# Optimization experiments

Hardware: AMD Instinct MI355X
Metric: run time of the kernel (lower is better)

The kernel has to match this reference:

```python
"""Two layers of a hybrid autoregressive decoder trunk with parallel head groups (Hymba-style).

Each layer, with post-LayerNorm DeepNorm residuals x <- LN(alpha*x + f(x)):
  1. half-step SwiGLU FFN (macaron, residual weight 1/2)
  2. token mixing: ONE combined input projection whose columns are partitioned among
     three head groups that all read the same normalised stream:
       A) differential attention (6 heads, two 64-d softmax maps per head, 128-d values, learned lambda, rotary)
       B) gated linear attention (4 heads, dk=64, dv=128, low-rank data-dependent decay, chunked causal scan)
       C) MoBA block-sparse attention (6 heads, 256-key blocks, top-3 past blocks by q.mean(k) + own causal block, rotary)
     head-group outputs are concatenated and passed through ONE output projection
  3. half-step SwiGLU FFN (macaron, residual weight 1/2)
  4. per-layer input embedding: (p[i] @ W_pe) * sigmoid(x @ W_pg)
Inputs: x (BATCH, SEQ, D_MODEL) f32, p (DEPTH, BATCH, SEQ, 256) f32, positions (BATCH, SEQ) int32, weights.
Output: (BATCH, SEQ, D_MODEL).
"""
import math
import jax
import jax.numpy as jnp
from jax import lax
import numpy as np

D_MODEL = 2048
BATCH = 4
SEQ = 2048
DEPTH = 2

HEAD_DIM = 128
N_HEADS = D_MODEL // HEAD_DIM
GLA_HEADS = N_HEADS // 4
DIFF_HEADS = (N_HEADS - GLA_HEADS) // 2
MOBA_HEADS = N_HEADS - GLA_HEADS - DIFF_HEADS
DIFF_QK_DIM = HEAD_DIM // 2
DIFF_Q_BLOCK = 128
GLA_DK = HEAD_DIM // 2
GLA_DV = HEAD_DIM
GLA_GATE_RANK = 16
GLA_TAU = 16.0
GLA_CHUNK = 64
MOBA_BLOCK = 256
MOBA_TOPK = 3
MOBA_Q_CHUNK = 32
ROPE_THETA = 10000.0
D_FF = ((8 * D_MODEL // 3 + 255) // 256) * 256
PLE_DIM = 256
LN_EPS = 1e-5
DEEPNORM_ALPHA = (2 * DEPTH) ** 0.25
DEEPNORM_BETA = (8 * DEPTH) ** -0.25

_IN_WIDTHS = (
    DIFF_HEADS * 2 * DIFF_QK_DIM,
    DIFF_HEADS * 2 * DIFF_QK_DIM,
    DIFF_HEADS * HEAD_DIM,
    GLA_HEADS * GLA_DK,
    GLA_HEADS * GLA_DK,
    GLA_HEADS * GLA_DV,
    GLA_HEADS * GLA_DV,
    GLA_GATE_RANK,
    MOBA_HEADS * HEAD_DIM,
    MOBA_HEADS * HEAD_DIM,
    MOBA_HEADS * HEAD_DIM,
)
D_IN = int(sum(_IN_WIDTHS))
IN_SPLITS = tuple(int(v) for v in np.cumsum(_IN_WIDTHS)[:-1])
MIX_WIDTH = (DIFF_HEADS + GLA_HEADS + MOBA_HEADS) * HEAD_DIM


def layer_norm(x, g, b):
    xf = x.astype(jnp.float32)
    mu = jnp.mean(xf, axis=-1, keepdims=True)
    var = jnp.mean(jnp.square(xf - mu), axis=-1, keepdims=True)
    return ((xf - mu) * lax.rsqrt(var + LN_EPS) * g + b).astype(x.dtype)


def rms_norm(x, g):
    xf = x.astype(jnp.float32)
    return (xf * lax.rsqrt(jnp.mean(xf * xf, axis=-1, keepdims=True) + LN_EPS) * g).astype(x.dtype)


def swiglu(h, w_gate, w_up, w_down):
    return (jax.nn.silu(h @ w_gate) * (h @ w_up)) @ w_down


def to_heads(t, n, d):
    b, s, _ = t.shape
    return t.reshape(b, s, n, d).transpose(0, 2, 1, 3)


def rope(t, positions):
    d = t.shape[-1]
    inv = ROPE_THETA ** (-jnp.arange(0, d, 2, dtype=jnp.float32) / d)
    ang = positions.astype(jnp.float32)[:, None, :, None] * inv
    cos, sin = jnp.cos(ang), jnp.sin(ang)
    tf = t.astype(jnp.float32)
    t1, t2 = tf[..., : d // 2], tf[..., d // 2:]
    return jnp.concatenate([t1 * cos - t2 * sin, t2 * cos + t1 * sin], axis=-1).astype(t.dtype)


def diff_attention(q1, q2, k1, k2, v, lam):
    b, h, s, dqk = q1.shape
    scale = dqk ** -0.5
    key_pos = jnp.arange(s)

    def block(i):
        qs = i * DIFF_Q_BLOCK
        q1b = lax.dynamic_slice_in_dim(q1, qs, DIFF_Q_BLOCK, axis=2)
        q2b = lax.dynamic_slice_in_dim(q2, qs, DIFF_Q_BLOCK, axis=2)
        mask = (qs + jnp.arange(DIFF_Q_BLOCK))[:, None] >= key_pos[None, :]
        s1 = jnp.einsum('bhqd,bhkd->bhqk', q1b, k1).astype(jnp.float32) * scale
        s2 = jnp.einsum('bhqd,bhkd->bhqk', q2b, k2).astype(jnp.float32) * scale
        a1 = jax.nn.softmax(jnp.where(mask, s1, -jnp.inf), axis=-1)
        a2 = jax.nn.softmax(jnp.where(mask, s2, -jnp.inf), axis=-1)
        a = (a1 - lam * a2).astype(v.dtype)
        return jnp.einsum('bhqk,bhkd->bhqd', a, v)

    out = lax.map(block, jnp.arange(s // DIFF_Q_BLOCK))
    return jnp.moveaxis(out, 0, 2).reshape(b, h, s, v.shape[-1])


def gla_chunked(q, k, v, log_a):
    dtype = v.dtype
    q, k, v, log_a = (t.astype(jnp.float32) for t in (q, k, v, log_a))
    b, h, s, dk = q.shape
    dv = v.shape[-1]
    n = s // GLA_CHUNK
    chunk = lambda t: jnp.moveaxis(t.reshape(b, h, n, GLA_CHUNK, t.shape[-1]), 2, 0)
    causal = jnp.tril(jnp.ones((GLA_CHUNK, GLA_CHUNK), dtype=bool))

    def step(state, inp):
        qc, kc, vc, gc = inp
        cum = jnp.cumsum(gc, axis=-2)
        inter = jnp.einsum('bhik,bhkv->bhiv', qc * jnp.exp(cum), state)
        rel = cum[:, :, :, None, :] - cum[:, :, None, :, :]
        decay = jnp.exp(jnp.where(causal[:, :, None], rel, -jnp.inf))
        att = jnp.einsum('bhik,bhjk,bhijk->bhij', qc, kc, decay)
        out = inter + jnp.einsum('bhij,bhjv->bhiv', att, vc)
        last = cum[:, :, -1:, :]
        new_state = jnp.exp(last[:, :, 0, :])[..., None] * state + jnp.einsum(
            'bhjk,bhjv->bhkv', kc * jnp.exp(last - cum), vc)
        return new_state, out

    state0 = jnp.zeros((b, h, dk, dv), jnp.float32)
    _, out = lax.scan(step, state0, (chunk(q), chunk(k), chunk(v), chunk(log_a)))
    return jnp.moveaxis(out, 0, 2).reshape(b, h, s, dv).astype(dtype)


def moba_attention(q, k, v):
    b, h, s, d = q.shape
    scale = d ** -0.5
    nb = -(-s // MOBA_BLOCK)
    pad = nb * MOBA_BLOCK - s
    kp = jnp.pad(k, ((0, 0), (0, 0), (0, pad), (0, 0)))
    vp = jnp.pad(v, ((0, 0), (0, 0), (0, pad), (0, 0)))
    kb = kp.reshape(b, h, nb, MOBA_BLOCK, d)
    vb = vp.reshape(b, h, nb, MOBA_BLOCK, d)
    kmean = jnp.mean(kb.astype(jnp.float32), axis=3)
    kt = min(MOBA_TOPK, nb)
    bi = jnp.arange(b)[:, None, None, None]
    hi = jnp.arange(h)[None, :, None, None]

    def chunk(c):
        qs = c * MOBA_Q_CHUNK
        own = qs // MOBA_BLOCK
        qc = lax.dynamic_slice_in_dim(q, qs, MOBA_Q_CHUNK, axis=2)
        gate = jnp.einsum('bhqd,bhnd->bhqn', qc.astype(jnp.float32), kmean)
        gate = jnp.where(jnp.arange(nb) < own, gate, -jnp.inf)
        _, idx = lax.top_k(gate, kt)
        valid = jnp.repeat(jnp.arange(kt) < own, MOBA_BLOCK)
        ksel = kb[bi, hi, idx]
        vsel = vb[bi, hi, idx]
        s_sel = jnp.einsum('bhqd,bhqrkd->bhqrk', qc, ksel).astype(jnp.float32) * scale
        s_sel = jnp.where(valid, s_sel.reshape(b, h, MOBA_Q_CHUNK, kt * MOBA_BLOCK), -jnp.inf)
        kown = lax.dynamic_slice_in_dim(kp, own * MOBA_BLOCK, MOBA_BLOCK, axis=2)
        vown = lax.dynamic_slice_in_dim(vp, own * MOBA_BLOCK, MOBA_BLOCK, axis=2)
        own_mask = (own * MOBA_BLOCK + jnp.arange(MOBA_BLOCK))[None, :] <= (qs + jnp.arange(MOBA_Q_CHUNK))[:, None]
        s_own = jnp.einsum('bhqd,bhkd->bhqk', qc, kown).astype(jnp.float32) * scale
        s_own = jnp.where(own_mask, s_own, -jnp.inf)
        probs = jax.nn.softmax(jnp.concatenate([s_sel, s_own], axis=-1), axis=-1).astype(v.dtype)
        p_sel = probs[..., : kt * MOBA_BLOCK].reshape(b, h, MOBA_Q_CHUNK, kt, MOBA_BLOCK)
        p_own = probs[..., kt * MOBA_BLOCK:]
        return (jnp.einsum('bhqrk,bhqrkd->bhqd', p_sel, vsel)
                + jnp.einsum('bhqk,bhkd->bhqd', p_own, vown))

    out = lax.map(chunk, jnp.arange(s // MOBA_Q_CHUNK))
    return jnp.moveaxis(out, 0, 2).reshape(b, h, s, d)


def token_mix(h, positions, w_in, w_out, diff_lambda, diff_norm_g, gla_gate_up, gla_gate_b,
              gla_norm_g, layer):
    b, s, _ = h.shape
    proj = h @ w_in
    dq, dk, dv, gq, gk, gv, gr, gg, mq, mk, mv = jnp.split(proj, IN_SPLITS, axis=-1)

    lam_init = 0.8 - 0.6 * math.exp(-0.3 * layer)
    lf = diff_lambda.astype(jnp.float32)
    lam = jnp.exp(jnp.sum(lf[0] * lf[1])) - jnp.exp(jnp.sum(lf[2] * lf[3])) + lam_init
    dq = dq.reshape(b, s, DIFF_HEADS, 2, DIFF_QK_DIM).transpose(0, 2, 3, 1, 4)
    dk = dk.reshape(b, s, DIFF_HEADS, 2, DIFF_QK_DIM).transpose(0, 2, 3, 1, 4)
    q1, q2 = rope(dq[:, :, 0], positions), rope(dq[:, :, 1], positions)
    k1, k2 = rope(dk[:, :, 0], positions), rope(dk[:, :, 1], positions)
    o_diff = diff_attention(q1, q2, k1, k2, to_heads(dv, DIFF_HEADS, HEAD_DIM), lam)
    o_diff = rms_norm(o_diff.transpose(0, 2, 1, 3), diff_norm_g) * (1.0 - lam_init)
    o_diff = o_diff.reshape(b, s, DIFF_HEADS * HEAD_DIM)

    log_a = jax.nn.log_sigmoid(gg @ gla_gate_up + gla_gate_b) / GLA_TAU
    o_gla = gla_chunked(to_heads(gq, GLA_HEADS, GLA_DK) * (GLA_DK ** -0.5),
                        to_heads(gk, GLA_HEADS, GLA_DK),
                        to_heads(gv, GLA_HEADS, GLA_DV),
                        to_heads(log_a, GLA_HEADS, GLA_DK))
    o_gla = rms_norm(o_gla.transpose(0, 2, 1, 3), gla_norm_g).reshape(b, s, GLA_HEADS * GLA_DV)
    o_gla = o_gla * jax.nn.silu(gr)

    o_moba = moba_attention(rope(to_heads(mq, MOBA_HEADS, HEAD_DIM), positions),
                            rope(to_heads(mk, MOBA_HEADS, HEAD_DIM), positions),
                            to_heads(mv, MOBA_HEADS, HEAD_DIM))
    o_moba = o_moba.transpose(0, 2, 1, 3).reshape(b, s, MOBA_HEADS * HEAD_DIM)

    return jnp.concatenate([o_diff, o_gla, o_moba], axis=-1) @ w_out


def setup_inputs(seed: int = 0) -> dict:
    key = jax.random.key(seed)
    ks = jax.random.split(key, 21)
    nrm = lambda k, shape, scale: jax.random.normal(k, shape, jnp.float32) * scale
    beta = DEEPNORM_BETA
    return {
        "x": nrm(ks[0], (BATCH, SEQ, D_MODEL), 1.0),
        "p": nrm(ks[1], (DEPTH, BATCH, SEQ, PLE_DIM), 1.0),
        "positions": jnp.broadcast_to(jnp.arange(SEQ, dtype=jnp.int32)[None, :], (BATCH, SEQ)),
        "w_in": nrm(ks[2], (DEPTH, D_MODEL, D_IN), D_MODEL ** -0.5),
        "w_out": nrm(ks[3], (DEPTH, MIX_WIDTH, D_MODEL), beta * MIX_WIDTH ** -0.5),
        "diff_lambda": nrm(ks[4], (DEPTH, 4, DIFF_QK_DIM), 0.1),
        "diff_norm_g": 1.0 + nrm(ks[5], (DEPTH, HEAD_DIM), 0.02),
        "gla_gate_up": nrm(ks[6], (DEPTH, GLA_GATE_RANK, GLA_HEADS * GLA_DK), GLA_GATE_RANK ** -0.5),
        "gla_gate_b": nrm(ks[7], (DEPTH, GLA_HEADS * GLA_DK), 0.1),
        "gla_norm_g": 1.0 + nrm(ks[8], (DEPTH, GLA_DV), 0.02),
        "ffn1_gate": nrm(ks[9], (DEPTH, D_MODEL, D_FF), D_MODEL ** -0.5),
        "ffn1_up": nrm(ks[10], (DEPTH, D_MODEL, D_FF), D_MODEL ** -0.5),
        "ffn1_down": nrm(ks[11], (DEPTH, D_FF, D_MODEL), beta * D_FF ** -0.5),
        "ffn2_gate": nrm(ks[12], (DEPTH, D_MODEL, D_FF), D_MODEL ** -0.5),
        "ffn2_up": nrm(ks[13], (DEPTH, D_MODEL, D_FF), D_MODEL ** -0.5),
        "ffn2_down": nrm(ks[14], (DEPTH, D_FF, D_MODEL), beta * D_FF ** -0.5),
        "w_pe": nrm(ks[15], (DEPTH, PLE_DIM, D_MODEL), beta * PLE_DIM ** -0.5),
        "w_pg": nrm(ks[16], (DEPTH, D_MODEL, D_MODEL), D_MODEL ** -0.5),
        "ln_g": 1.0 + nrm(ks[17], (DEPTH, 4, D_MODEL), 0.02),
        "ln_b": nrm(ks[18], (DEPTH, 4, D_MODEL), 0.02),
    }


def reference(x, p, positions, w_in, w_out, diff_lambda, diff_norm_g, gla_gate_up, gla_gate_b,
              gla_norm_g, ffn1_gate, ffn1_up, ffn1_down, ffn2_gate, ffn2_up, ffn2_down,
              w_pe, w_pg, ln_g, ln_b):
    a = DEEPNORM_ALPHA
    for i in range(DEPTH):
        x = layer_norm(a * x + 0.5 * swiglu(x, ffn1_gate[i], ffn1_up[i], ffn1_down[i]), ln_g[i, 0], ln_b[i, 0])
        x = layer_norm(a * x + token_mix(x, positions, w_in[i], w_out[i], diff_lambda[i], diff_norm_g[i],
                                         gla_gate_up[i], gla_gate_b[i], gla_norm_g[i], i),
                       ln_g[i, 1], ln_b[i, 1])
        x = layer_norm(a * x + 0.5 * swiglu(x, ffn2_gate[i], ffn2_up[i], ffn2_down[i]), ln_g[i, 2], ln_b[i, 2])
        e = (p[i] @ w_pe[i]) * jax.nn.sigmoid(x @ w_pg[i])
        x = layer_norm(a * x + e, ln_g[i, 3], ln_b[i, 3])
    return x
```

## Files before the change

### kernel.hip

```cpp
#include <hip/hip_runtime.h>
#include <hip/hip_cooperative_groups.h>
#include <cstdio>
#include <cstdint>
namespace cg = cooperative_groups;

#define LAS __attribute__((address_space(3)))
typedef unsigned short bf16_t;
typedef short bf16x8 __attribute__((ext_vector_type(8)));
typedef float f32x2 __attribute__((ext_vector_type(2)));
typedef float f32x4 __attribute__((ext_vector_type(4)));
typedef float f32x16 __attribute__((ext_vector_type(16)));
typedef unsigned u32x2 __attribute__((ext_vector_type(2)));
typedef unsigned u32x4 __attribute__((ext_vector_type(4)));

constexpr int NB = 4, SEQ = 2048, DM = 2048, MTOK = NB * SEQ, FF = 5632, DIN = 6160, PLE = 256, DEPTH = 2;
constexpr int PROJW = 4096;
constexpr int C_DQ = 0, C_DK = 768, C_MQ = 1536, C_MK = 2304, C_GQ = 3072, C_GK = 3328, C_GR = 3584;
constexpr int W_DQ = 0, W_DK = 768, W_DV = 1536, W_GQ = 2304, W_GK = 2560, W_GV = 2816, W_GR = 3328, W_GG = 3840, W_MQ = 3856, W_MK = 4624, W_MV = 5392;
constexpr float LN_EPS = 1e-5f;
constexpr float ALPHA = 1.4142135623730951f;
constexpr float LOG2E = 1.4426950408889634f;
constexpr float NEG_BIG = -1.0e30f;

constexpr size_t MiB = 1u << 20;
constexpr size_t WL_GU1 = 0, WL_D1 = 44 * MiB, WL_IN = 66 * MiB, WL_V = 82 * MiB, WL_OUT = 90 * MiB, WL_GU2 = 98 * MiB, WL_D2 = 142 * MiB, WL_PE = 164 * MiB, WL_PG = 165 * MiB, WL_GG = 173 * MiB, WL_SIZE = 174 * MiB;
constexpr size_t WS_CTL = 0;
constexpr size_t WS_W = 1 * MiB;
constexpr size_t WS_X = WS_W + 2 * WL_SIZE;
constexpr size_t WS_XB = WS_X + 64 * MiB;
constexpr size_t WS_H = WS_XB + 32 * MiB;
constexpr size_t WS_PROJ = WS_H + 88 * MiB;
constexpr size_t WS_VT = WS_PROJ + 64 * MiB;
constexpr size_t WS_MIX = WS_VT + 32 * MiB;
constexpr size_t WS_PB = WS_MIX + 32 * MiB;
constexpr size_t WS_R128 = WS_PB + 8 * MiB;
constexpr size_t WS_R64 = WS_R128 + 4 * MiB;
constexpr size_t WS_GG = WS_R64 + 2 * MiB;
constexpr size_t WS_QT = WS_GG + 1 * MiB;
constexpr size_t WS_KT = WS_QT + 4 * MiB;
constexpr size_t WS_KTT = WS_KT + 4 * MiB;
constexpr size_t WS_EL = WS_KTT + 4 * MiB;
constexpr size_t WS_KM = WS_EL + 1 * MiB;
constexpr size_t WS_OI = WS_KM + 1 * MiB;
constexpr size_t WS_DST = WS_OI + 16 * MiB;
constexpr size_t WS_SBT = WS_DST + 16 * MiB;
constexpr size_t WS_END = WS_SBT + 8 * MiB;

constexpr int LDS_BYTES = 147456;
constexpr int NWAVES = 8, NTHREADS = 512;

__device__ __forceinline__ float bf2f(bf16_t b) { return __uint_as_float(((unsigned)b) << 16); }
__device__ __forceinline__ float bflo(unsigned w) { return __uint_as_float(w << 16); }
__device__ __forceinline__ float bfhi(unsigned w) { return __uint_as_float(w & 0xffff0000u); }
typedef __bf16 bf16x2_t __attribute__((ext_vector_type(2)));
__device__ __forceinline__ unsigned pk_bf16(float lo, float hi) { f32x2 v = {lo, hi}; bf16x2_t b = __builtin_convertvector(v, bf16x2_t); return __builtin_bit_cast(unsigned, b); }
__device__ __forceinline__ float wave_sum(float v) {
#pragma unroll
    for (int o = 1; o < 64; o <<= 1) v += __shfl_xor(v, o);
    return v;
}
__device__ __forceinline__ float fexp2(float x) { return __builtin_amdgcn_exp2f(x); }
__device__ __forceinline__ float fsigmoid(float x) { return __builtin_amdgcn_rcpf(1.f + fexp2(-x * LOG2E)); }
__device__ __forceinline__ int crow(int reg, int h) { return (reg & 3) + 8 * (reg >> 2) + 4 * h; }
#define MFMA32(a, b, c) __builtin_amdgcn_mfma_f32_32x32x16_bf16((a), (b), (c), 0, 0, 0)
#define LDS_WAIT() asm volatile("s_waitcnt lgkmcnt(0)" ::: "memory")
__device__ __forceinline__ bf16x8 pack8(const f32x16& x, int s) {
    u32x4 p;
    p.x = pk_bf16(x[8 * s + 0], x[8 * s + 1]); p.y = pk_bf16(x[8 * s + 2], x[8 * s + 3]);
    p.z = pk_bf16(x[8 * s + 4], x[8 * s + 5]); p.w = pk_bf16(x[8 * s + 6], x[8 * s + 7]);
    return __builtin_bit_cast(bf16x8, p);
}

namespace pg8 {
constexpr int BM = 256, BK = 64, HALF = 128, HTB = HALF * BK * 2, STAGE_BYTES = 8 * HTB, NXCD = 8, WGM = 8;
__host__ __device__ __forceinline__ int lds_byte(int r, int c) { const int st = (r >> 4) * 2 + (c >> 5), rr = r & 15, cc = c & 31, ob = rr * 64 + cc * 2; return st * 1024 + (ob ^ (((ob >> 9) & 1) << 5)); }
__host__ __device__ __forceinline__ void stage_rc(int b, int& R, int& C) { const int st = b / 1024, sb = b % 1024, swz = sb ^ (((sb >> 9) & 1) << 5); R = (st >> 1) * 16 + swz / 64; C = (st & 1) * 32 + (swz % 64) / 2; }
__host__ __device__ __forceinline__ int perm32(int rho) { const int n = rho >> 4, i = rho & 15; return 8 * (i >> 2) + 4 * n + (i & 3); }
struct Unit { int pm, pn; };
struct Gemm { const bf16_t* A; const bf16_t* Bt; int M, N, K; };
struct StaticOrder {
    int nM, nN, nwg, G, c;
    __host__ __device__ void init(int M, int N, int G_, int c_) { nM = M / BM; nN = N / BM; nwg = nM * nN; G = G_; c = c_; }
    __host__ __device__ bool next(int i, Unit& u) const {
        const long L = (long)i * G + c; if (L >= nwg) return false;
        int wgid = (int)L; { const int q = nwg / NXCD, r = nwg % NXCD, xcd = wgid % NXCD, off = wgid / NXCD; wgid = (xcd < r ? xcd * (q + 1) : r * (q + 1) + (xcd - r) * q) + off; }
        const int nig = WGM * nN, gid = wgid / nig, fm = gid * WGM, gsz = (nM - fm) < WGM ? (nM - fm) : WGM;
        u.pm = fm + ((wgid % nig) % gsz); u.pn = (wgid % nig) / gsz; return true;
    }
    __device__ __forceinline__ void a_ready(const Unit&) const {}
    __device__ __forceinline__ void done(const Unit&) const {}
};

template <class Epi, class Sched, bool ALIGN_EPI = false, bool SP2 = false>
__device__ __forceinline__ void gemm_phase(LAS unsigned char* lds, const Gemm g, const Sched& S, const Epi& E, const int tid) {
    const int wid = __builtin_amdgcn_readfirstlane(tid >> 6), lane = tid & 63, wr = wid >> 2, wc = wid & 3, fr = lane & 15, fq = lane >> 4;
    const int K = g.K, nt = K / BK;
    unsigned voffA[2], voffB[2];
#pragma unroll
    for (int i = 0; i < 2; ++i) { int R, C; stage_rc(tid * 16 + i * 8192, R, C); const int Rb = Epi::PERM ? ((R & ~31) + perm32(R & 31)) : R;
        voffA[i] = (unsigned)(R * K + C) * 2u; voffB[i] = (unsigned)(Rb * K + C) * 2u; }
    const size_t kstep = (size_t)(BK * 2);
    const size_t hstep = (size_t)HALF * K * 2;
    const size_t tstep = 2 * hstep;
    const unsigned ldsw = (unsigned)wid * 1024u;
    const int aoff = lds_byte(wr * 64 + fr, fq * 8), boff = lds_byte(wc * 32 + fr, fq * 8);
#define PG8_SA(b, h) (((b) * 2 + (h)) * HTB)
#define PG8_SB(b, h) ((4 + (b) * 2 + (h)) * HTB)
#define PG8_STAGE(bufoff, gbase, voff) do { _Pragma("unroll") for (int _i = 0; _i < 2; ++_i) \
        __builtin_amdgcn_global_load_lds((const unsigned*)((const char*)(gbase) + (voff)[_i]), (LAS unsigned*)(lds + (bufoff) + ldsw + _i * 8192), 16, 0, 0); } while (0)
#define PG8_LDA(dst, b, h) do { _Pragma("unroll") for (int m = 0; m < 4; ++m) _Pragma("unroll") for (int k = 0; k < 2; ++k) dst[m][k] = *(const LAS bf16x8*)(lds + PG8_SA(b, h) + aoff + m * 2048 + k * 1024); } while (0)
#define PG8_LDB(dst, b, h) do { _Pragma("unroll") for (int n = 0; n < 2; ++n) _Pragma("unroll") for (int k = 0; k < 2; ++k) dst[n][k] = *(const LAS bf16x8*)(lds + PG8_SB(b, h) + boff + n * 2048 + k * 1024); } while (0)
#define PG8_MMA(ai, bj, At, Bt) do { __builtin_amdgcn_s_setprio(1); _Pragma("unroll") for (int m = 0; m < 4; ++m) _Pragma("unroll") for (int n = 0; n < 2; ++n) _Pragma("unroll") for (int k = 0; k < 2; ++k) \
        acc[ai][bj][m][n] = __builtin_amdgcn_mfma_f32_16x16x32_bf16(Bt[n][k], At[m][k], acc[ai][bj][m][n], 0, 0, 0); __builtin_amdgcn_s_setprio(0); } while (0)
#define PG8_WAIT_V(n) asm volatile("s_waitcnt vmcnt(" #n ")" ::: "memory")
#define PG8_WAIT_L(n) asm volatile("s_waitcnt lgkmcnt(" #n ")" ::: "memory")
#define PG8_BAR __builtin_amdgcn_s_barrier()
#define PG8_SCHED __builtin_amdgcn_sched_barrier(0)
    Unit cur, nxt; int ui = 0;
    if (!S.next(0, cur)) return;
    f32x4 acc[2][2][4][2];
#pragma unroll
    for (int a = 0; a < 2; ++a)
#pragma unroll
        for (int b = 0; b < 2; ++b)
#pragma unroll
            for (int m = 0; m < 4; ++m)
#pragma unroll
                for (int n = 0; n < 2; ++n) acc[a][b][m][n] = (f32x4){0.f, 0.f, 0.f, 0.f};
    bf16x8 At[4][2], B0[2][2], B1[2][2];
    const char* cA = (const char*)g.A + (size_t)cur.pm * tstep; const char* cB = (const char*)g.Bt + (size_t)cur.pn * tstep;
    S.a_ready(cur);
    if constexpr (SP2) {
        PG8_STAGE(PG8_SB(0, 0), cB, voffB); PG8_STAGE(PG8_SB(0, 1), cB + hstep, voffB); PG8_STAGE(PG8_SA(0, 0), cA, voffA); PG8_STAGE(PG8_SA(0, 1), cA + hstep, voffA);
        if (wr == 1) PG8_BAR;
        PG8_WAIT_V(2); PG8_BAR;
        PG8_STAGE(PG8_SB(1, 0), cB + kstep, voffB); PG8_STAGE(PG8_SA(1, 0), cA + kstep, voffA); PG8_STAGE(PG8_SB(1, 1), cB + hstep + kstep, voffB);
        PG8_WAIT_V(6); PG8_BAR;
    } else {
        PG8_STAGE(PG8_SB(0, 0), cB, voffB); PG8_STAGE(PG8_SA(0, 0), cA, voffA); PG8_STAGE(PG8_SB(0, 1), cB + hstep, voffB); PG8_STAGE(PG8_SA(0, 1), cA + hstep, voffA);
        if (wr == 1) PG8_BAR;
        PG8_WAIT_V(4); PG8_BAR;
        PG8_STAGE(PG8_SB(1, 0), cB + kstep, voffB); PG8_STAGE(PG8_SA(1, 0), cA + kstep, voffA); PG8_STAGE(PG8_SB(1, 1), cB + hstep + kstep, voffB);
        PG8_WAIT_V(6); PG8_BAR;
    }
    for (;;) {
        const bool has_next = S.next(ui + 1, nxt);
        const char* nA = has_next ? (const char*)g.A + (size_t)nxt.pm * tstep : cA; const char* nB = has_next ? (const char*)g.Bt + (size_t)nxt.pn * tstep : cB;
        for (int t = 0; t < nt; t += 2) {
            const bool last = (t == nt - 2);
            const char* a1 = cA + (size_t)(t + 1) * kstep;
            const char* a2 = last ? nA : cA + (size_t)(t + 2) * kstep; const char* b2 = last ? nB : cB + (size_t)(t + 2) * kstep;
            const char* a3 = a2 + kstep; const char* b3 = b2 + kstep;
            if (last && has_next) S.a_ready(nxt);
            if constexpr (SP2) {
            PG8_LDB(B0, 0, 0); PG8_LDB(B1, 0, 1); PG8_SCHED; PG8_LDA(At, 0, 0); PG8_STAGE(PG8_SA(1, 1), a1 + hstep, voffA);
            PG8_WAIT_V(8); PG8_WAIT_L(0); PG8_BAR; PG8_MMA(0, 0, At, B0); PG8_MMA(0, 1, At, B1); PG8_BAR; PG8_SCHED;
            PG8_LDA(At, 0, 1); PG8_STAGE(PG8_SB(0, 0), b2, voffB); PG8_STAGE(PG8_SB(0, 1), b2 + hstep, voffB); PG8_STAGE(PG8_SA(0, 0), a2, voffA);
            PG8_WAIT_V(8); PG8_WAIT_L(0); PG8_BAR; PG8_MMA(1, 0, At, B0); PG8_MMA(1, 1, At, B1); PG8_BAR; PG8_SCHED;
            PG8_LDB(B0, 1, 0); PG8_LDB(B1, 1, 1); PG8_SCHED; PG8_LDA(At, 1, 0); PG8_STAGE(PG8_SA(0, 1), a2 + hstep, voffA);
            PG8_WAIT_V(8); PG8_WAIT_L(0); PG8_BAR; PG8_MMA(0, 0, At, B0); PG8_MMA(0, 1, At, B1); PG8_BAR; PG8_SCHED;
            PG8_LDA(At, 1, 1); PG8_STAGE(PG8_SB(1, 0), b3, voffB); PG8_STAGE(PG8_SB(1, 1), b3 + hstep, voffB); PG8_STAGE(PG8_SA(1, 0), a3, voffA);
            PG8_WAIT_V(8); PG8_WAIT_L(0); PG8_BAR; PG8_MMA(1, 0, At, B0); PG8_MMA(1, 1, At, B1); PG8_BAR; PG8_SCHED;
            } else {
            PG8_LDB(B0, 0, 0); PG8_SCHED; PG8_LDA(At, 0, 0); PG8_STAGE(PG8_SA(1, 1), a1 + hstep, voffA);
            PG8_WAIT_L(8); PG8_BAR; PG8_WAIT_L(0); PG8_MMA(0, 0, At, B0); PG8_BAR; PG8_SCHED;
            PG8_LDB(B1, 0, 1); PG8_STAGE(PG8_SB(0, 0), b2, voffB);
            PG8_BAR; PG8_WAIT_L(0); PG8_MMA(0, 1, At, B1); PG8_BAR;
            PG8_LDA(At, 0, 1); PG8_STAGE(PG8_SA(0, 0), a2, voffA);
            PG8_BAR; PG8_WAIT_L(0); PG8_MMA(1, 0, At, B0); PG8_BAR; PG8_SCHED;
            PG8_STAGE(PG8_SB(0, 1), b2 + hstep, voffB);
            PG8_WAIT_V(6); PG8_BAR; PG8_MMA(1, 1, At, B1); PG8_BAR;
            PG8_LDB(B0, 1, 0); PG8_SCHED; PG8_LDA(At, 1, 0); PG8_STAGE(PG8_SA(0, 1), a2 + hstep, voffA);
            PG8_WAIT_L(8); PG8_BAR; PG8_WAIT_L(0); PG8_MMA(0, 0, At, B0); PG8_BAR; PG8_SCHED;
            PG8_LDB(B1, 1, 1); PG8_STAGE(PG8_SB(1, 0), b3, voffB);
            PG8_BAR; PG8_WAIT_L(0); PG8_MMA(0, 1, At, B1); PG8_BAR;
            PG8_LDA(At, 1, 1); PG8_STAGE(PG8_SA(1, 0), a3, voffA);
            PG8_BAR; PG8_WAIT_L(0); PG8_MMA(1, 0, At, B0); PG8_BAR; PG8_SCHED;
            PG8_STAGE(PG8_SB(1, 1), b3 + hstep, voffB);
            PG8_WAIT_V(6); PG8_BAR; PG8_MMA(1, 1, At, B1); PG8_BAR;
            }
        }
        if constexpr (ALIGN_EPI) { if (wr == 0) PG8_BAR; }
        E(acc, cur, wr, wc, fr, fq); S.done(cur);
        if (!has_next) break;
#pragma unroll
        for (int a = 0; a < 2; ++a)
#pragma unroll
            for (int b = 0; b < 2; ++b)
#pragma unroll
                for (int m = 0; m < 4; ++m)
#pragma unroll
                    for (int n = 0; n < 2; ++n) acc[a][b][m][n] = (f32x4){0.f, 0.f, 0.f, 0.f};
        cur = nxt; cA = nA; cB = nB; ++ui;
        if constexpr (ALIGN_EPI) { if (wr == 1) PG8_BAR; }
    }
    PG8_WAIT_V(0);
    if constexpr (!ALIGN_EPI) { if (wr == 0) PG8_BAR; }
    PG8_BAR;
#undef PG8_SA
#undef PG8_SB
#undef PG8_STAGE
#undef PG8_LDA
#undef PG8_LDB
#undef PG8_MMA
#undef PG8_WAIT_V
#undef PG8_WAIT_L
#undef PG8_BAR
#undef PG8_SCHED
}

typedef const f32x4 (&AccRef)[2][2][4][2];

struct EpiSwiGLU {
    static constexpr bool PERM = true;
    bf16_t* H;
    __device__ __forceinline__ void operator()(AccRef acc, const Unit& u, int wr, int wc, int fr, int fq) const {
        const int row0 = u.pm * BM + wr * 64 + fr, col0 = u.pn * 128 + wc * 32 + 8 * fq;
#pragma unroll
        for (int ai = 0; ai < 2; ++ai)
#pragma unroll
            for (int m = 0; m < 4; ++m) {
                float o[8];
#pragma unroll
                for (int n = 0; n < 2; ++n)
#pragma unroll
                    for (int j = 0; j < 4; ++j) { const float g = acc[ai][0][m][n][j], up = acc[ai][1][m][n][j]; o[4 * n + j] = g * fsigmoid(g) * up; }
                u32x4 w; w.x = pk_bf16(o[0], o[1]); w.y = pk_bf16(o[2], o[3]); w.z = pk_bf16(o[4], o[5]); w.w = pk_bf16(o[6], o[7]);
                *(u32x4*)(H + (size_t)(row0 + ai * HALF + m * 16) * FF + col0) = w;
            }
    }
};
struct EpiResid {
    static constexpr bool PERM = false;
    const float* src; float* dst; float alpha, beta;
    __device__ __forceinline__ void operator()(AccRef acc, const Unit& u, int wr, int wc, int fr, int fq) const {
        const int row0 = u.pm * BM + wr * 64 + fr, col0 = u.pn * BM + wc * 32 + 4 * fq;
#pragma unroll
        for (int ai = 0; ai < 2; ++ai)
#pragma unroll
            for (int m = 0; m < 4; ++m) { const size_t ro = (size_t)(row0 + ai * HALF + m * 16) * DM + col0;
#pragma unroll
                for (int bj = 0; bj < 2; ++bj)
#pragma unroll
                    for (int n = 0; n < 2; ++n) { const f32x4 xv = *(const f32x4*)(src + ro + bj * HALF + n * 16); *(f32x4*)(dst + ro + bj * HALF + n * 16) = xv * alpha + acc[ai][bj][m][n] * beta; } }
    }
};
struct EpiF32 {
    static constexpr bool PERM = false;
    float* C;
    __device__ __forceinline__ void operator()(AccRef acc, const Unit& u, int wr, int wc, int fr, int fq) const {
        const int row0 = u.pm * BM + wr * 64 + fr, col0 = u.pn * BM + wc * 32 + 4 * fq;
#pragma unroll
        for (int ai = 0; ai < 2; ++ai)
#pragma unroll
            for (int m = 0; m < 4; ++m) { const size_t ro = (size_t)(row0 + ai * HALF + m * 16) * DM + col0;
#pragma unroll
                for (int bj = 0; bj < 2; ++bj)
#pragma unroll
                    for (int n = 0; n < 2; ++n) *(f32x4*)(C + ro + bj * HALF + n * 16) = acc[ai][bj][m][n]; }
    }
};
struct EpiGate {
    static constexpr bool PERM = false;
    const float* src; float* dst; const float* E1; float alpha;
    __device__ __forceinline__ void operator()(AccRef acc, const Unit& u, int wr, int wc, int fr, int fq) const {
        const int row0 = u.pm * BM + wr * 64 + fr, col0 = u.pn * BM + wc * 32 + 4 * fq;
#pragma unroll
        for (int ai = 0; ai < 2; ++ai)
#pragma unroll
            for (int m = 0; m < 4; ++m) { const size_t ro = (size_t)(row0 + ai * HALF + m * 16) * DM + col0;
#pragma unroll
                for (int bj = 0; bj < 2; ++bj)
#pragma unroll
                    for (int n = 0; n < 2; ++n) { const size_t o = ro + bj * HALF + n * 16; const f32x4 xv = *(const f32x4*)(src + o), ev = *(const f32x4*)(E1 + o); const f32x4 a = acc[ai][bj][m][n];
                        f32x4 r; r.x = xv.x * alpha + ev.x * fsigmoid(a.x); r.y = xv.y * alpha + ev.y * fsigmoid(a.y); r.z = xv.z * alpha + ev.z * fsigmoid(a.z); r.w = xv.w * alpha + ev.w * fsigmoid(a.w);
                        *(f32x4*)(dst + o) = r; } }
    }
};
struct EpiVt {
    static constexpr bool PERM = false;
    bf16_t* VT;
    __device__ __forceinline__ void operator()(AccRef acc, const Unit& u, int wr, int wc, int fr, int fq) const {
        const int row0 = u.pm * BM + wr * 64 + fr, col0 = u.pn * BM + wc * 32 + 8 * (fq & 1) + 4 * (fq >> 1);
#pragma unroll
        for (int ai = 0; ai < 2; ++ai)
#pragma unroll
            for (int m = 0; m < 4; ++m) { bf16_t* rp = VT + (size_t)(row0 + ai * HALF + m * 16) * MTOK + col0;
#pragma unroll
                for (int bj = 0; bj < 2; ++bj)
#pragma unroll
                    for (int n = 0; n < 2; ++n) { const f32x4 a = acc[ai][bj][m][n]; u32x2 w; w.x = pk_bf16(a.x, a.y); w.y = pk_bf16(a.z, a.w); *(u32x2*)(rp + bj * HALF + n * 16) = w; } }
    }
};
struct EpiProj {
    static constexpr bool PERM = true;
    bf16_t* P; const float* rope128; const float* rope64;
    __device__ __forceinline__ void operator()(AccRef acc, const Unit& u, int wr, int wc, int fr, int fq) const {
        const int pn = u.pn, row0 = u.pm * BM + wr * 64 + fr;
        if (pn < 12) {
            const bool isdiff = pn < 6; const int pp = isdiff ? pn : pn - 6; const int g = pp / 3, tg = pp % 3;
            const float sc = (g == 0) ? (isdiff ? 0.125f * LOG2E : 0.08838834764831845f * LOG2E) : 1.f;
            int fbase, col1, half, rpitch; const float* rt0;
            if (isdiff) { fbase = 8 * fq; col1 = g * 768 + (tg * 4 + wc) * 64 + fbase; half = 32; rpitch = 64; rt0 = rope64; }
            else { fbase = 32 * (wc & 1) + 8 * fq; col1 = C_MQ + g * 768 + (tg * 2 + (wc >> 1)) * 128 + fbase; half = 64; rpitch = 128; rt0 = rope128; }
#pragma unroll
            for (int ai = 0; ai < 2; ++ai)
#pragma unroll
                for (int m = 0; m < 4; ++m) { const int row = row0 + ai * HALF + m * 16;
                    const f32x4* rt = (const f32x4*)(rt0 + (size_t)row * rpitch + 2 * fbase);
                    float o1[8], o2[8];
#pragma unroll
                    for (int q = 0; q < 4; ++q) { const f32x4 cs = rt[q];
#pragma unroll
                        for (int e = 0; e < 2; ++e) { const int idx = 2 * q + e; const float a = acc[ai][0][m][idx >> 2][idx & 3], b = acc[ai][1][m][idx >> 2][idx & 3];
                            const float c = e ? cs.z : cs.x, s = e ? cs.w : cs.y; o1[idx] = (a * c - b * s) * sc; o2[idx] = (b * c + a * s) * sc; } }
                    bf16_t* rp = P + (size_t)row * PROJW + col1;
                    u32x4 w; w.x = pk_bf16(o1[0], o1[1]); w.y = pk_bf16(o1[2], o1[3]); w.z = pk_bf16(o1[4], o1[5]); w.w = pk_bf16(o1[6], o1[7]); *(u32x4*)rp = w;
                    w.x = pk_bf16(o2[0], o2[1]); w.y = pk_bf16(o2[2], o2[3]); w.z = pk_bf16(o2[4], o2[5]); w.w = pk_bf16(o2[6], o2[7]); *(u32x4*)(rp + half) = w; }
        } else {
            const int col0 = C_GQ + (pn - 12) * 256 + wc * 32 + 8 * fq;
#pragma unroll
            for (int ai = 0; ai < 2; ++ai)
#pragma unroll
                for (int m = 0; m < 4; ++m) { bf16_t* rp = P + (size_t)(row0 + ai * HALF + m * 16) * PROJW + col0;
#pragma unroll
                    for (int bj = 0; bj < 2; ++bj) { const f32x4 v0 = acc[ai][bj][m][0], v1 = acc[ai][bj][m][1]; u32x4 w; w.x = pk_bf16(v0.x, v0.y); w.y = pk_bf16(v0.z, v0.w); w.z = pk_bf16(v1.x, v1.y); w.w = pk_bf16(v1.z, v1.w); *(u32x4*)(rp + bj * HALF) = w; } }
        }
    }
};
}

struct Args { const float* in[20]; float* out; unsigned char* ws; int ph_lo, ph_hi; int use_sync, pad; };

typedef const __attribute__((address_space(4))) Args* ArgsP;
struct Ctx { int tid, lane, wave, gw, NGW, G, bid; LAS unsigned char* lds; unsigned char* ws; };

__device__ __forceinline__ void transpose_item(const float* __restrict__ W, int ldw, int src_col0, bf16_t* WT, int K, int dst_row0, int k0, LAS float* scr, int lane) {
#pragma unroll 8
    for (int i = 0; i < 32; ++i) { const int kk = 2 * i + (lane >> 5); scr[kk * 33 + (lane & 31)] = W[(size_t)(k0 + kk) * ldw + src_col0 + (lane & 31)]; }
    LDS_WAIT();
    const int c = lane & 7;
#pragma unroll
    for (int j = 0; j < 4; ++j) { const int n = (lane >> 3) + 8 * j; const LAS float* s = scr + (8 * c) * 33 + n;
        u32x4 o; o.x = pk_bf16(s[0 * 33], s[1 * 33]); o.y = pk_bf16(s[2 * 33], s[3 * 33]); o.z = pk_bf16(s[4 * 33], s[5 * 33]); o.w = pk_bf16(s[6 * 33], s[7 * 33]);
        *(u32x4*)(WT + (size_t)(dst_row0 + n) * K + k0 + 8 * c) = o; }
    LDS_WAIT();
}
__device__ __forceinline__ int win_src_col(int gidx) {
    const int pn = gidx >> 3, w = gidx & 7;
    if (pn < 6) { const int g = pn / 3, tg = pn % 3, half = w >> 2, u = w & 3; return (g ? W_DK : W_DQ) + (tg * 4 + u) * 64 + half * 32; }
    if (pn < 12) { const int pp = pn - 6, g = pp / 3, tg = pp % 3, half = w >> 2, ww = w & 3; return (g ? W_MK : W_MQ) + (tg * 2 + (ww >> 1)) * 128 + half * 64 + (ww & 1) * 32; }
    if (pn == 12) return W_GQ + 32 * w;
    if (pn == 13) return W_GK + 32 * w;
    return W_GR + (pn - 14) * 256 + 32 * w;
}
__device__ __forceinline__ void prologue(ArgsP a, const Ctx& c) {
    LAS float* scr = (LAS float*)(c.lds + c.wave * 16384);
    constexpr int I_GU = 32 * 352, I_D = 88 * 64, I_IN = 32 * 128, I_SQ = 32 * 64, I_PE = 4 * 64;
    constexpr int PER_LAYER = 2 * I_GU + 2 * I_D + I_IN + 3 * I_SQ + I_PE;
    for (int it = c.gw; it < 2 * PER_LAYER; it += c.NGW) {
        const int l = it / PER_LAYER; int r = it - l * PER_LAYER;
        unsigned char* wl = c.ws + WS_W + (size_t)l * WL_SIZE;
        if (r < 2 * I_GU) {
            const int second = r >= I_GU; if (second) r -= I_GU;
            const int kb = r / 352, gidx = r % 352, pn = gidx >> 3, w = gidx & 7;
            const float* src = a->in[(second ? 13 : 10) + (w >> 2)] + (size_t)l * DM * FF;
            transpose_item(src, FF, 128 * pn + 32 * (w & 3), (bf16_t*)(wl + (second ? WL_GU2 : WL_GU1)), DM, 32 * gidx, 64 * kb, scr, c.lane); continue; }
        r -= 2 * I_GU;
        if (r < 2 * I_D) { const int second = r >= I_D; if (second) r -= I_D; const int kb = r / 64, nb = r % 64;
            transpose_item(a->in[second ? 15 : 12] + (size_t)l * FF * DM, DM, 32 * nb, (bf16_t*)(wl + (second ? WL_D2 : WL_D1)), FF, 32 * nb, 64 * kb, scr, c.lane); continue; }
        r -= 2 * I_D;
        if (r < I_IN) { const int kb = r / 128, gidx = r % 128;
            transpose_item(a->in[3] + (size_t)l * DM * DIN, DIN, win_src_col(gidx), (bf16_t*)(wl + WL_IN), DM, 32 * gidx, 64 * kb, scr, c.lane); continue; }
        r -= I_IN;
        if (r < I_SQ) { const int kb = r / 64, nb = r % 64, row0 = 32 * nb; const int sc = row0 < 768 ? W_DV + row0 : (row0 < 1280 ? W_GV + (row0 - 768) : W_MV + (row0 - 1280));
            transpose_item(a->in[3] + (size_t)l * DM * DIN, DIN, sc, (bf16_t*)(wl + WL_V), DM, row0, 64 * kb, scr, c.lane); continue; }
        r -= I_SQ;
        if (r < I_SQ) { const int kb = r / 64, nb = r % 64; transpose_item(a->in[4] + (size_t)l * DM * DM, DM, 32 * nb, (bf16_t*)(wl + WL_OUT), DM, 32 * nb, 64 * kb, scr, c.lane); continue; }
        r -= I_SQ;
        if (r < I_SQ) { const int kb = r / 64, nb = r % 64; transpose_item(a->in[17] + (size_t)l * DM * DM, DM, 32 * nb, (bf16_t*)(wl + WL_PG), DM, 32 * nb, 64 * kb, scr, c.lane); continue; }
        r -= I_SQ;
        { const int kb = r / 64, nb = r % 64; transpose_item(a->in[16] + (size_t)l * PLE * DM, DM, 32 * nb, (bf16_t*)(wl + WL_PE), PLE, 32 * nb, 64 * kb, scr, c.lane); }
    }
    { const float* x = a->in[0]; bf16_t* xb = (bf16_t*)(c.ws + WS_XB);
      for (int m = c.gw; m < MTOK; m += c.NGW) { const f32x4* xr = (const f32x4*)(x + (size_t)m * DM) + c.lane; u32x2* o = (u32x2*)(xb + (size_t)m * DM) + c.lane;
#pragma unroll
          for (int j = 0; j < 8; ++j) { const f32x4 v = xr[64 * j]; u32x2 w; w.x = pk_bf16(v.x, v.y); w.y = pk_bf16(v.z, v.w); o[64 * j] = w; } } }
    { const float* p = a->in[1]; bf16_t* pb = (bf16_t*)(c.ws + WS_PB);
      for (int m = c.gw; m < 2 * MTOK; m += c.NGW) { const f32x4 v = *((const f32x4*)(p + (size_t)m * PLE) + c.lane); u32x2 w; w.x = pk_bf16(v.x, v.y); w.y = pk_bf16(v.z, v.w); *((u32x2*)(pb + (size_t)m * PLE) + c.lane) = w; } }
    { const int* pos = (const int*)a->in[2]; float* r128 = (float*)(c.ws + WS_R128); float* r64 = (float*)(c.ws + WS_R64);
      const int gt = c.gw * 64 + c.lane, NT = c.NGW * 64;
      for (int idx = gt; idx < MTOK * 64; idx += NT) { const int m = idx >> 6, f = idx & 63;
          const float inv = exp2f(-(float)f * (13.287712379549449f / 64.f));
          const float ang = (float)pos[m] * inv;
          const double rev = (double)ang * 0.15915494309189535; const float fr = (float)(rev - rint(rev));
          const float cv = __builtin_amdgcn_cosf(fr), sv = __builtin_amdgcn_sinf(fr);
          r128[2 * idx] = cv; r128[2 * idx + 1] = sv;
          if ((f & 1) == 0) { const int i2 = m * 32 + (f >> 1); r64[2 * i2] = cv; r64[2 * i2 + 1] = sv; } } }
    { const int gt = c.gw * 64 + c.lane, NT = c.NGW * 64;
      for (int idx = gt; idx < 2 * 16 * DM; idx += NT) { const int l = idx / (16 * DM), rr = (idx / DM) & 15, k = idx % DM;
          ((bf16_t*)(c.ws + WS_W + (size_t)l * WL_SIZE + WL_GG))[rr * DM + k] = (bf16_t)(pk_bf16(a->in[3][(size_t)l * DM * DIN + (size_t)k * DIN + W_GG + rr], 0.f) & 0xffffu); } }
}

__device__ __forceinline__ void ln_phase(const Ctx& c, const float* z, float* xo, bf16_t* xbo, const float* g, const float* b) {
    for (int m = c.gw; m < MTOK; m += c.NGW) {
        const f32x4* zr = (const f32x4*)(z + (size_t)m * DM) + c.lane;
        f32x4 v[8]; float s = 0.f;
#pragma unroll
        for (int j = 0; j < 8; ++j) { v[j] = zr[64 * j]; s += (v[j].x + v[j].y) + (v[j].z + v[j].w); }
        const float mean = wave_sum(s) * (1.f / DM); float s2 = 0.f;
#pragma unroll
        for (int j = 0; j < 8; ++j) { v[j] = v[j] - mean; s2 += (v[j].x * v[j].x + v[j].y * v[j].y) + (v[j].z * v[j].z + v[j].w * v[j].w); }
        const float rstd = 1.f / sqrtf(wave_sum(s2) * (1.f / DM) + LN_EPS);
        f32x4* xr = (f32x4*)(xo + (size_t)m * DM) + c.lane;
#pragma unroll
        for (int j = 0; j < 8; ++j) { const f32x4 gv = ((const f32x4*)g)[c.lane + 64 * j], bv = ((const f32x4*)b)[c.lane + 64 * j]; const f32x4 o = v[j] * rstd * gv + bv; xr[64 * j] = o;
            if (xbo) { u32x2 w; w.x = pk_bf16(o.x, o.y); w.y = pk_bf16(o.z, o.w); ((u32x2*)(xbo + (size_t)m * DM) + c.lane)[64 * j] = w; } }
    }
}

__device__ __forceinline__ void gg_phase(const Ctx& c, const bf16_t* xb, const bf16_t* wgg, float* gg) {
    const int row = c.lane & 15, quad = c.lane >> 4;
    for (int t = c.gw; t < MTOK / 16; t += c.NGW) {
        f32x4 acc = {0.f, 0.f, 0.f, 0.f};
        const bf16_t* ap = xb + (size_t)(t * 16 + row) * DM + quad * 8; const bf16_t* bp = wgg + (size_t)row * DM + quad * 8;
#pragma unroll 8
        for (int k0 = 0; k0 < DM; k0 += 32) { const bf16x8 av = *(const bf16x8*)(ap + k0), bv = *(const bf16x8*)(bp + k0); acc = __builtin_amdgcn_mfma_f32_16x16x32_bf16(av, bv, acc, 0, 0, 0); }
#pragma unroll
        for (int j = 0; j < 4; ++j) gg[(size_t)(t * 16 + quad * 4 + j) * 16 + row] = acc[j];
    }
}

__device__ __forceinline__ int perm23(int t) { return (t & ~12) | ((t & 4) << 1) | ((t & 8) >> 1); }
__device__ __forceinline__ void post_phase(const Ctx& c, ArgsP a, int l) {
    const bf16_t* proj = (const bf16_t*)(c.ws + WS_PROJ); const float* gg = (const float*)(c.ws + WS_GG);
    bf16_t* QT = (bf16_t*)(c.ws + WS_QT); bf16_t* KT = (bf16_t*)(c.ws + WS_KT); bf16_t* KTT = (bf16_t*)(c.ws + WS_KTT);
    float* EL = (float*)(c.ws + WS_EL); bf16_t* KM = (bf16_t*)(c.ws + WS_KM);
    const float* gate_up = a->in[7] + (size_t)l * 16 * 256; const float* gate_b = a->in[8] + (size_t)l * 256;
    for (int task = c.gw; task < 512 + 192; task += c.NGW) {
        if (task < 512) {
            const int bh = task >> 5, ch = task & 31, b = bh >> 2, hh = bh & 3, k = c.lane;
            float up[16];
#pragma unroll
            for (int r = 0; r < 16; ++r) up[r] = gate_up[r * 256 + hh * 64 + k];
            const float bias = gate_b[hh * 64 + k];
            float cum = 0.f;
            const int tok0 = b * SEQ + ch * 64; const size_t rb = (size_t)bh * SEQ + ch * 64;
            for (int t8 = 0; t8 < 8; ++t8) {
                unsigned kk[8];
#pragma unroll
                for (int tt = 0; tt < 8; ++tt) { const int t = t8 * 8 + tt; const int tok = tok0 + t;
                    const f32x4* gp = (const f32x4*)(gg + (size_t)tok * 16);
                    float pre = bias;
#pragma unroll
                    for (int q = 0; q < 4; ++q) { const f32x4 gv = gp[q]; pre += gv.x * up[4 * q] + gv.y * up[4 * q + 1] + gv.z * up[4 * q + 2] + gv.w * up[4 * q + 3]; }
                    const float ls = fminf(pre, 0.f) - log1pf(expf(-fabsf(pre)));
                    cum += ls * (1.f / 16.f);
                    const float qv = bf2f(proj[(size_t)tok * PROJW + C_GQ + hh * 64 + k]), kv = bf2f(proj[(size_t)tok * PROJW + C_GK + hh * 64 + k]);
                    const float qt = qv * expf(cum) * 0.125f, kt = kv * expf(-cum);
                    const bf16_t qb = (bf16_t)(pk_bf16(qt, 0.f) & 0xffffu), kb = (bf16_t)(pk_bf16(kt, 0.f) & 0xffffu);
                    QT[(rb + t) * 64 + k] = qb; KT[(rb + t) * 64 + k] = kb; kk[tt] = kb; }
                bf16_t* dst = KTT + ((size_t)(bh * 32 + ch) * 64 + k) * 64 + (t8 >> 2) * 32;
                const int t8l = t8 & 3;
                u32x2 w0, w1; w0.x = kk[0] | (kk[1] << 16); w0.y = kk[2] | (kk[3] << 16); w1.x = kk[4] | (kk[5] << 16); w1.y = kk[6] | (kk[7] << 16);
                *(u32x2*)(dst + (t8l >> 1) * 16 + 0 * 8 + (t8l & 1) * 4) = w0;
                *(u32x2*)(dst + (t8l >> 1) * 16 + 1 * 8 + (t8l & 1) * 4) = w1;
            }
            EL[(size_t)(bh * 32 + ch) * 64 + k] = expf(cum);
            asm volatile("s_waitcnt vmcnt(0)" ::: "memory");
            {
                const int r = c.lane & 31, h = c.lane >> 5;
                const bf16_t* QTb = QT + rb * 64; const bf16_t* KTb = KT + rb * 64; const bf16_t* KTTb = KTT + (size_t)(bh * 32 + ch) * 4096;
                f32x16 x00, x01, x11;
#pragma unroll
                for (int i = 0; i < 16; ++i) { x00[i] = 0.f; x01[i] = 0.f; x11[i] = 0.f; }
#pragma unroll
                for (int ks = 0; ks < 4; ++ks) {
                    const bf16x8 k0 = *(const bf16x8*)(KTb + (size_t)r * 64 + 16 * ks + 8 * h), k1 = *(const bf16x8*)(KTb + (size_t)(32 + r) * 64 + 16 * ks + 8 * h);
                    const bf16x8 q0 = *(const bf16x8*)(QTb + (size_t)r * 64 + 16 * ks + 8 * h), q1 = *(const bf16x8*)(QTb + (size_t)(32 + r) * 64 + 16 * ks + 8 * h);
                    x00 = MFMA32(k0, q0, x00); x01 = MFMA32(k0, q1, x01); x11 = MFMA32(k1, q1, x11);
                }
#pragma unroll
                for (int i = 0; i < 16; ++i) if (crow(i, h) > r) { x00[i] = 0.f; x11[i] = 0.f; }
                const bf16x8 p00a = pack8(x00, 0), p00b = pack8(x00, 1), p01a = pack8(x01, 0), p01b = pack8(x01, 1), p11a = pack8(x11, 0), p11b = pack8(x11, 1);
                bf16x8 ka0[4], ka1[4];
#pragma unroll
                for (int ts = 0; ts < 4; ++ts) { ka0[ts] = *(const bf16x8*)(KTTb + (size_t)r * 64 + 16 * ts + 8 * h); ka1[ts] = *(const bf16x8*)(KTTb + (size_t)(32 + r) * 64 + 16 * ts + 8 * h); }
                float* OI = (float*)(c.ws + WS_OI) + (rb) * 128; float* DST = (float*)(c.ws + WS_DST) + (size_t)(bh * 32 + ch) * 8192;
                const bf16_t* VTb = (const bf16_t*)(c.ws + WS_VT) + (size_t)(768 + hh * 128 + r) * MTOK + (size_t)tok0 + 8 * h;
                for (int sl = 0; sl < 4; ++sl) {
                    bf16x8 vb[4];
#pragma unroll
                    for (int ts = 0; ts < 4; ++ts) vb[ts] = *(const bf16x8*)(VTb + (size_t)(32 * sl) * MTOK + 16 * ts);
                    f32x16 o0, o1, d0, d1;
#pragma unroll
                    for (int i = 0; i < 16; ++i) { o0[i] = 0.f; o1[i] = 0.f; d0[i] = 0.f; d1[i] = 0.f; }
                    o0 = MFMA32(vb[0], p00a, o0); o0 = MFMA32(vb[1], p00b, o0);
                    o1 = MFMA32(vb[0], p01a, o1); o1 = MFMA32(vb[1], p01b, o1); o1 = MFMA32(vb[2], p11a, o1); o1 = MFMA32(vb[3], p11b, o1);
#pragma unroll
                    for (int ts = 0; ts < 4; ++ts) { d0 = MFMA32(vb[ts], ka0[ts], d0); d1 = MFMA32(vb[ts], ka1[ts], d1); }
#pragma unroll
                    for (int q = 0; q < 4; ++q) { f32x4 v0, v1; v0.x = o0[4 * q]; v0.y = o0[4 * q + 1]; v0.z = o0[4 * q + 2]; v0.w = o0[4 * q + 3]; v1.x = o1[4 * q]; v1.y = o1[4 * q + 1]; v1.z = o1[4 * q + 2]; v1.w = o1[4 * q + 3];
                        *(f32x4*)(OI + (size_t)r * 128 + 32 * sl + 8 * q + 4 * h) = v0; *(f32x4*)(OI + (size_t)(32 + r) * 128 + 32 * sl + 8 * q + 4 * h) = v1; }
#pragma unroll
                    for (int i = 0; i < 16; ++i) { DST[(size_t)(32 * sl + crow(i, h)) * 64 + r] = d0[i]; DST[(size_t)(32 * sl + crow(i, h)) * 64 + 32 + r] = d1[i]; }
                }
            }
        } else {
            const int t2 = task - 512, b = t2 / 48, hd = (t2 / 8) % 6, blk = t2 & 7;
            const bf16_t* kp = proj + (size_t)(b * SEQ + blk * 256) * PROJW + C_MK + hd * 128 + 2 * c.lane;
            float s0 = 0.f, s1 = 0.f;
#pragma unroll 8
            for (int t = 0; t < 256; ++t) { const unsigned w = *(const unsigned*)(kp + (size_t)t * PROJW); s0 += bflo(w); s1 += bfhi(w); }
            *(unsigned*)(KM + (size_t)((b * 6 + hd) * 8 + blk) * 128 + 2 * c.lane) = pk_bf16(s0 * (1.f / 256.f), s1 * (1.f / 256.f));
        }
    }
}

template <int DQ, bool QLDS>
__device__ __forceinline__ void attn_pass(const bf16_t* qrow  , const bf16_t* kbase  , const bf16_t* vbase  ,
                                          int qt, int own, unsigned selmask, int r, int h, f32x16 (&O)[4], LAS unsigned char* wlds  ) {
    constexpr int NKS = DQ / 16;
    bf16x8 qf[QLDS ? 1 : NKS];
    if constexpr (QLDS) {
#pragma unroll
        for (int ks = 0; ks < NKS; ++ks) *(LAS bf16x8*)(wlds + ks * 1024) = *(const bf16x8*)(qrow + 16 * ks);
    } else {
#pragma unroll
        for (int ks = 0; ks < NKS; ++ks) qf[ks] = *(const bf16x8*)(qrow + 16 * ks);
    }
#pragma unroll
    for (int t = 0; t < 4; ++t)
#pragma unroll
        for (int i = 0; i < 16; ++i) O[t][i] = 0.f;
    unsigned bmask = 0u;
    for (int n = 0; n < own; ++n) if (__ballot((selmask >> n) & 1u) != 0ull) bmask |= 1u << n;
    bmask |= 0xffffff00u | (0xffu & ~((1u << own) - 1u));
    bmask = (unsigned)__builtin_amdgcn_readfirstlane((int)bmask);
    float m = NEG_BIG, l = 0.f;
    int kt = 8 * __builtin_ctz(bmask);
    bf16x8 kf[NKS], vf[8];
    { const bf16_t* kp = kbase + (size_t)(kt * 32) * PROJW;
#pragma unroll
      for (int ks = 0; ks < NKS; ++ks) kf[ks] = *(const bf16x8*)(kp + 16 * ks);
      const bf16_t* vp = vbase + kt * 32;
#pragma unroll
      for (int t = 0; t < 4; ++t) { vf[2 * t] = *(const bf16x8*)(vp + (size_t)(32 * t) * MTOK); vf[2 * t + 1] = *(const bf16x8*)(vp + (size_t)(32 * t) * MTOK + 16); } }
    while (kt <= qt) {
        int nk = kt + 1;
        if ((nk & 7) == 0) { const unsigned rem = bmask >> (nk >> 3); nk += 8 * __builtin_ctz(rem); }
        const int pk = nk <= qt ? nk : qt;
        const int n = kt >> 3;
        const bool vis = (n >= own) || ((selmask >> n) & 1u);
        f32x16 s;
#pragma unroll
        for (int i = 0; i < 16; ++i) s[i] = 0.f;
        if constexpr (QLDS) {
            LAS unsigned char* ql = wlds; asm volatile("" : "+v"(ql));
#pragma unroll
            for (int ks = 0; ks < NKS; ++ks) { const bf16x8 qq = *(const LAS bf16x8*)(ql + ks * 1024); s = MFMA32(kf[ks], qq, s); }
        } else {
#pragma unroll
            for (int ks = 0; ks < NKS; ++ks) s = MFMA32(kf[ks], qf[ks], s);
        }
        __builtin_amdgcn_sched_barrier(0);
        { const bf16_t* kp = kbase + (size_t)(pk * 32) * PROJW;
#pragma unroll
          for (int ks = 0; ks < NKS; ++ks) kf[ks] = *(const bf16x8*)(kp + 16 * ks); }
        __builtin_amdgcn_sched_barrier(0);
        if (kt == qt) {
#pragma unroll
            for (int i = 0; i < 16; ++i) if (crow(i, h) > r) s[i] = NEG_BIG;
        }
        if (!vis) {
#pragma unroll
            for (int i = 0; i < 16; ++i) s[i] = NEG_BIG;
        }
        float mx = fmaxf(fmaxf(fmaxf(s[0], s[1]), fmaxf(s[2], s[3])), fmaxf(fmaxf(s[4], s[5]), fmaxf(s[6], s[7])));
        mx = fmaxf(mx, fmaxf(fmaxf(fmaxf(s[8], s[9]), fmaxf(s[10], s[11])), fmaxf(fmaxf(s[12], s[13]), fmaxf(s[14], s[15]))));
        if (__ballot(mx > m + 8.f) != 0ull) {
            mx = fmaxf(mx, __shfl_xor(mx, 32));
            const float mn = fmaxf(m, mx), alpha = fexp2(m - mn); m = mn; l *= alpha;
#pragma unroll
            for (int t = 0; t < 4; ++t) O[t] = O[t] * alpha;
        }
#pragma unroll
        for (int i = 0; i < 16; ++i) s[i] = fexp2(s[i] - m);
        l += ((s[0] + s[1]) + (s[2] + s[3])) + ((s[4] + s[5]) + (s[6] + s[7])) + ((s[8] + s[9]) + (s[10] + s[11])) + ((s[12] + s[13]) + (s[14] + s[15]));
        const bf16x8 p0 = pack8(s, 0), p1 = pack8(s, 1);
#pragma unroll
        for (int t = 0; t < 4; ++t) { O[t] = MFMA32(vf[2 * t], p0, O[t]); O[t] = MFMA32(vf[2 * t + 1], p1, O[t]); }
        __builtin_amdgcn_sched_barrier(0);
        { const bf16_t* vp = vbase + pk * 32;
#pragma unroll
          for (int t = 0; t < 4; ++t) { vf[2 * t] = *(const bf16x8*)(vp + (size_t)(32 * t) * MTOK); vf[2 * t + 1] = *(const bf16x8*)(vp + (size_t)(32 * t) * MTOK + 16); } }
        kt = nk;
    }
    l += __shfl_xor(l, 32);
    const float inv = 1.f / l;
#pragma unroll
    for (int t = 0; t < 4; ++t) O[t] = O[t] * inv;
}

__device__ __forceinline__ void store_o(bf16_t* orow  , const f32x16 (&O)[4]) {
#pragma unroll
    for (int t = 0; t < 4; ++t)
#pragma unroll
        for (int q = 0; q < 4; ++q) { u32x2 w; w.x = pk_bf16(O[t][4 * q], O[t][4 * q + 1]); w.y = pk_bf16(O[t][4 * q + 2], O[t][4 * q + 3]); *(u32x2*)(orow + 32 * t + 8 * q) = w; }
}

__device__ __forceinline__ void diff_task(const Ctx& c, ArgsP a, int l, int bh, int qt) {
    const int b = bh / 6, hd = bh % 6, r = c.lane & 31, h = c.lane >> 5;
    const bf16_t* proj = (const bf16_t*)(c.ws + WS_PROJ); const bf16_t* VT = (const bf16_t*)(c.ws + WS_VT); bf16_t* mix = (bf16_t*)(c.ws + WS_MIX);
    const float* lf = a->in[5] + (size_t)l * 256;
    const float d1 = wave_sum(lf[c.lane] * lf[64 + c.lane]), d2 = wave_sum(lf[128 + c.lane] * lf[192 + c.lane]);
    const float lam_init = 0.8f - 0.6f * expf(-0.3f * (float)l);
    const float lam = expf(d1) - expf(d2) + lam_init;
    const size_t tokq = (size_t)b * SEQ + qt * 32 + r;
    const bf16_t* kb = proj + ((size_t)b * SEQ + r) * PROJW + C_DK + hd * 128 + 8 * h;
    const bf16_t* vb = VT + (size_t)(hd * 128 + r) * MTOK + (size_t)b * SEQ + 8 * h;
    f32x16 O1[4];
    LAS unsigned char* wl = c.lds + c.wave * 16384 + c.lane * 16;
    {
        f32x16 O2[4];
        attn_pass<64, false>(proj + tokq * PROJW + C_DQ + hd * 128 + 64 + 8 * h, kb + 64, vb, qt, 0, 0u, r, h, O2, wl);
#pragma unroll
        for (int t = 0; t < 4; ++t)
#pragma unroll
            for (int q = 0; q < 4; ++q) { f32x4 v; v.x = O2[t][4 * q]; v.y = O2[t][4 * q + 1]; v.z = O2[t][4 * q + 2]; v.w = O2[t][4 * q + 3]; *(LAS f32x4*)(wl + (t * 4 + q) * 1024) = v; }
    }
    attn_pass<64, false>(proj + tokq * PROJW + C_DQ + hd * 128 + 8 * h, kb, vb, qt, 0, 0u, r, h, O1, wl);
    float ss = 0.f;
#pragma unroll
    for (int t = 0; t < 4; ++t)
#pragma unroll
        for (int q = 0; q < 4; ++q) { const f32x4 o2 = *(const LAS f32x4*)(wl + (t * 4 + q) * 1024);
            float v;
            v = O1[t][4 * q] - lam * o2.x; O1[t][4 * q] = v; ss += v * v;
            v = O1[t][4 * q + 1] - lam * o2.y; O1[t][4 * q + 1] = v; ss += v * v;
            v = O1[t][4 * q + 2] - lam * o2.z; O1[t][4 * q + 2] = v; ss += v * v;
            v = O1[t][4 * q + 3] - lam * o2.w; O1[t][4 * q + 3] = v; ss += v * v; }
    ss += __shfl_xor(ss, 32);
    const float rs = (1.f - lam_init) / sqrtf(ss * (1.f / 128.f) + LN_EPS);
    const float* gn = a->in[6] + (size_t)l * 128 + 4 * h;
#pragma unroll
    for (int t = 0; t < 4; ++t)
#pragma unroll
        for (int q = 0; q < 4; ++q) { const f32x4 gv = *(const f32x4*)(gn + 32 * t + 8 * q);
            O1[t][4 * q] *= rs * gv.x; O1[t][4 * q + 1] *= rs * gv.y; O1[t][4 * q + 2] *= rs * gv.z; O1[t][4 * q + 3] *= rs * gv.w; }
    store_o(mix + tokq * DM + hd * 128 + 4 * h, O1);
}

__device__ __forceinline__ void moba_task(const Ctx& c, int bh, int qt) {
    const int b = bh / 6, hd = bh % 6, r = c.lane & 31, h = c.lane >> 5;
    const bf16_t* proj = (const bf16_t*)(c.ws + WS_PROJ); const bf16_t* VT = (const bf16_t*)(c.ws + WS_VT); bf16_t* mix = (bf16_t*)(c.ws + WS_MIX);
    const bf16_t* KM = (const bf16_t*)(c.ws + WS_KM) + (size_t)(b * 6 + hd) * 8 * 128;
    const size_t tokq = (size_t)b * SEQ + qt * 32 + r;
    const bf16_t* qrow = proj + tokq * PROJW + C_MQ + hd * 128 + 8 * h;
    const int own = qt >> 3;
    unsigned selmask = 0u;
    if (own > 3) {
        f32x16 g;
#pragma unroll
        for (int i = 0; i < 16; ++i) g[i] = 0.f;
#pragma unroll
        for (int ks = 0; ks < 8; ++ks) { bf16x8 kf = {0, 0, 0, 0, 0, 0, 0, 0}; if (r < 8) kf = *(const bf16x8*)(KM + r * 128 + 16 * ks + 8 * h);
            const bf16x8 qf = *(const bf16x8*)(qrow + 16 * ks); g = MFMA32(kf, qf, g); }
        float gate[8];
#pragma unroll
        for (int i = 0; i < 4; ++i) { const float mine = g[i], other = __shfl_xor(mine, 32); gate[i] = h ? other : mine; gate[4 + i] = h ? mine : other; }
#pragma unroll
        for (int n = 0; n < 8; ++n) { int rank = 0;
#pragma unroll
            for (int mm = 0; mm < 8; ++mm) { if (mm == n) continue; const bool ahead = (gate[mm] > gate[n]) || (gate[mm] == gate[n] && mm < n); rank += (mm < own && ahead) ? 1 : 0; }
            if (n < own && rank < 3) selmask |= 1u << n; }
    } else selmask = 0xffu;
    f32x16 O[4];
    attn_pass<128, true>(qrow, proj + ((size_t)b * SEQ + r) * PROJW + C_MK + hd * 128 + 8 * h, VT + (size_t)(1280 + hd * 128 + r) * MTOK + (size_t)b * SEQ + 8 * h, qt, own, selmask, r, h, O, c.lds + c.wave * 16384 + c.lane * 16);
    store_o(mix + tokq * DM + 1280 + hd * 128 + 4 * h, O);
}

__device__ __forceinline__ void gla_scan_phase(const Ctx& c) {
    const float* DST = (const float*)(c.ws + WS_DST); const float* EL = (const float*)(c.ws + WS_EL); bf16_t* SBT = (bf16_t*)(c.ws + WS_SBT);
    for (int idx = c.gw * 64 + c.lane; idx < 16 * 8192; idx += c.NGW * 64) {
        const int bh = idx >> 13, e = idx & 8191, k = e & 63;
        float S = 0.f;
#pragma unroll 8
        for (int ch = 0; ch < 32; ++ch) {
            const size_t o = (size_t)(bh * 32 + ch) * 8192 + e;
            SBT[o] = (bf16_t)(pk_bf16(S, 0.f) & 0xffffu);
            S = EL[(size_t)(bh * 32 + ch) * 64 + k] * (S + DST[o]);
        }
    }
}
__device__ __forceinline__ void gla_final_task(const Ctx& c, ArgsP a, int l, int bh, int ch) {
    const int r = c.lane & 31, h = c.lane >> 5, b = bh >> 2, hh = bh & 3;
    const bf16_t* QT = (const bf16_t*)(c.ws + WS_QT) + ((size_t)bh * SEQ + ch * 64) * 64;
    const bf16_t* SBT = (const bf16_t*)(c.ws + WS_SBT) + (size_t)(bh * 32 + ch) * 8192;
    const float* OI = (const float*)(c.ws + WS_OI) + ((size_t)bh * SEQ + ch * 64) * 128;
    const bf16_t* proj = (const bf16_t*)(c.ws + WS_PROJ); bf16_t* mix = (bf16_t*)(c.ws + WS_MIX);
    const float* gn = a->in[9] + (size_t)l * 128 + 4 * h;
    for (int it = 0; it < 2; ++it) {
        f32x16 acc[4];
        const float* oi = OI + (size_t)(32 * it + r) * 128 + 4 * h;
#pragma unroll
        for (int dt = 0; dt < 4; ++dt)
#pragma unroll
            for (int q = 0; q < 4; ++q) { const f32x4 v = *(const f32x4*)(oi + 32 * dt + 8 * q); acc[dt][4 * q] = v.x; acc[dt][4 * q + 1] = v.y; acc[dt][4 * q + 2] = v.z; acc[dt][4 * q + 3] = v.w; }
#pragma unroll
        for (int ks = 0; ks < 4; ++ks) {
            const bf16x8 qf = *(const bf16x8*)(QT + (size_t)(32 * it + r) * 64 + 16 * ks + 8 * h);
#pragma unroll
            for (int dt = 0; dt < 4; ++dt) { const bf16x8 sf = *(const bf16x8*)(SBT + (size_t)(32 * dt + r) * 64 + 16 * ks + 8 * h); acc[dt] = MFMA32(sf, qf, acc[dt]); }
        }
        float ss = 0.f;
#pragma unroll
        for (int dt = 0; dt < 4; ++dt)
#pragma unroll
            for (int i = 0; i < 16; ++i) ss += acc[dt][i] * acc[dt][i];
        ss += __shfl_xor(ss, 32);
        const float rs = 1.f / sqrtf(ss * (1.f / 128.f) + LN_EPS);
        const size_t tok = (size_t)b * SEQ + ch * 64 + 32 * it + r;
        const bf16_t* gp = proj + tok * PROJW + C_GR + hh * 128 + 4 * h; bf16_t* mp = mix + tok * DM + 768 + hh * 128 + 4 * h;
#pragma unroll
        for (int dt = 0; dt < 4; ++dt)
#pragma unroll
            for (int q = 0; q < 4; ++q) { const u32x2 gw = *(const u32x2*)(gp + 32 * dt + 8 * q); const f32x4 gv = *(const f32x4*)(gn + 32 * dt + 8 * q);
                const float g0 = bflo(gw.x), g1 = bfhi(gw.x), g2 = bflo(gw.y), g3 = bfhi(gw.y);
                const float o0 = acc[dt][4 * q] * rs * gv.x * (g0 * fsigmoid(g0)), o1 = acc[dt][4 * q + 1] * rs * gv.y * (g1 * fsigmoid(g1));
                const float o2 = acc[dt][4 * q + 2] * rs * gv.z * (g2 * fsigmoid(g2)), o3 = acc[dt][4 * q + 3] * rs * gv.w * (g3 * fsigmoid(g3));
                u32x2 w; w.x = pk_bf16(o0, o1); w.y = pk_bf16(o2, o3); *(u32x2*)(mp + 32 * dt + 8 * q) = w; }
    }
}

__device__ __forceinline__ void attn_phase(const Ctx& c, ArgsP a, int l, int ctr_slot) {
    unsigned* ctr0 = (unsigned*)(c.ws + WS_CTL) + 64 * ctr_slot;
    const int myq = (int)(__builtin_amdgcn_s_getreg((3 << 11) | 20) & 7u);
    for (int qi = 0; qi < 8; ++qi) {
        const int q = (myq + qi) & 7;
        unsigned* ctr = ctr0 + 64 * q;
        for (;;) {
            int t = 0;
            if (c.lane == 0) t = (int)atomicAdd(ctr, 1u);
            t = __builtin_amdgcn_readfirstlane(t);
            if (t >= 448) break;
            if (t >= 384) { const int f = (t - 384) * 8 + q; gla_final_task(c, a, l, f >> 5, f & 31); continue; }
            const int grp = t / 192, u = t % 192, qt = 63 - u / 3, j = grp * 3 + u % 3, hh48 = j * 8 + q;
            if (hh48 < 24) diff_task(c, a, l, hh48, qt); else moba_task(c, hh48 - 24, qt);
        }
    }
}

#define XB_TMO      128
#define XB_XCNT(j)  (256  + 64 * (j))
#define XB_XSUB(j)  (1280 + 64 * (j))
#define XB_XGEN(j)  (2304 + 64 * (j))
#define XB_TOP      3328
#define XB_TOPGEN   3392
#define XB_SPIN_CAP (1u << 22)
__device__ __forceinline__ unsigned xb_ld(unsigned* p)              { return __hip_atomic_load(p, __ATOMIC_RELAXED, __HIP_MEMORY_SCOPE_AGENT); }
__device__ __forceinline__ unsigned xb_add(unsigned* p, unsigned v) { return __hip_atomic_fetch_add(p, v, __ATOMIC_RELAXED, __HIP_MEMORY_SCOPE_AGENT); }
__device__ __forceinline__ unsigned xb_xcc_id() { return (unsigned)__builtin_amdgcn_s_getreg((3 << 11) | 20) & 0xFu; }
#define XB_SPIN(cond, bar) do { unsigned _sp = 0; while (cond) { __builtin_amdgcn_s_sleep(1); \
    if ((++_sp & 255u) == 0u) { if (xb_ld(&(bar)[XB_TMO])) break; if (_sp > XB_SPIN_CAP) { atomicAdd(&(bar)[XB_TMO], 1u); break; } } } } while (0)
__device__ __forceinline__ void xcd_barrier_complete(unsigned* bar, unsigned x, unsigned G, unsigned& nloc, unsigned& nx) {
    unsigned sum, cnt, mine, sp = 0u;
    for (;;) {
        sum = 0u; cnt = 0u; mine = 0u;
#pragma unroll
        for (unsigned j = 0; j < 16; ++j) { const unsigned cc = xb_ld(&bar[XB_XCNT(j)]); sum += cc; cnt += (cc > 0u) ? 1u : 0u; mine = (j == x) ? cc : mine; }
        if (sum == G) break;
        __builtin_amdgcn_s_sleep(1);
        if ((++sp & 255u) == 0u) { if (xb_ld(&bar[XB_TMO])) break; if (sp > XB_SPIN_CAP) { atomicAdd(&bar[XB_TMO], 1u); break; } }
    }
    nloc = mine > 0u ? mine : 1u; nx = cnt > 0u ? cnt : 1u;
}
__device__ __forceinline__ void xcd_barrier(unsigned* bar, volatile LAS unsigned* st, unsigned G) {
    asm volatile("s_waitcnt vmcnt(0)" ::: "memory");
    __syncthreads();
    if (threadIdx.x == 0) {
        const unsigned x = xb_xcc_id();
        __builtin_amdgcn_s_waitcnt(0);
        unsigned nloc = st[0], nx = st[1];
        if (nloc == 0u) { xcd_barrier_complete(bar, x, G, nloc, nx); st[0] = nloc; st[1] = nx; }
        const unsigned old = xb_add(&bar[XB_XSUB(x)], 1u);
        const unsigned gen = old / nloc;
        if (old + 1u == (gen + 1u) * nloc) {
            __builtin_amdgcn_fence(__ATOMIC_RELEASE, "agent");
            asm volatile("s_waitcnt vmcnt(0)" ::: "memory");
            const unsigned og = xb_add(&bar[XB_TOP], 1u);
            const unsigned tg = og / nx;
            if (og + 1u == (tg + 1u) * nx) xb_add(&bar[XB_TOPGEN], 1u);
            else XB_SPIN(xb_ld(&bar[XB_TOPGEN]) == tg, bar);
            __builtin_amdgcn_fence(__ATOMIC_ACQUIRE, "agent");
            xb_add(&bar[XB_XGEN(x)], 1u);
            asm volatile("s_waitcnt vmcnt(0)" ::: "memory");
        } else {
            XB_SPIN(xb_ld(&bar[XB_XGEN(x)]) == gen, bar);
            __builtin_amdgcn_fence(__ATOMIC_ACQUIRE, "agent");
            asm volatile("s_waitcnt vmcnt(0)" ::: "memory");
        }
    }
    __syncthreads();
}

__global__ void __launch_bounds__(NTHREADS, 2) fwd_megakernel(Args args) {
    extern __shared__ __attribute__((aligned(16))) unsigned char lds_raw[];
    cg::grid_group grid = cg::this_grid();
    ArgsP ap0 = (ArgsP)__builtin_amdgcn_kernarg_segment_ptr();
    const int ph_lo = ap0->ph_lo, ph_hi = ap0->ph_hi, use_sync = ap0->use_sync;
    {
        volatile LAS unsigned* st0 = (volatile LAS unsigned*)((LAS unsigned char*)lds_raw + 131072 + 512);
        if (threadIdx.x == 0) { st0[0] = 0u; st0[1] = 0u; (void)xb_add((unsigned*)(ap0->ws + WS_CTL) + 4096 + XB_XCNT(xb_xcc_id()), 1u); }
        __syncthreads();
    }
    for (int ph = ph_lo; ph < ph_hi; ++ph) {
        if (ph > ph_lo && use_sync) {
            if (ph == ph_lo + 1) grid.sync();
            else xcd_barrier((unsigned*)(ap0->ws + WS_CTL) + 4096, (volatile LAS unsigned*)((LAS unsigned char*)lds_raw + 131072 + 512), gridDim.x);
        }
        ArgsP ap = ap0; asm volatile("" : "+s"(ap));
        int tid_ = threadIdx.x; asm volatile("" : "+v"(tid_));
        unsigned char* ws = ap->ws;
        int bid_ = blockIdx.x, G_ = gridDim.x; asm volatile("" : "+s"(bid_), "+s"(G_));
        Ctx c; c.tid = tid_; c.lane = c.tid & 63; c.wave = __builtin_amdgcn_readfirstlane(c.tid >> 6); c.G = G_; c.bid = bid_;
        c.gw = c.bid * NWAVES + c.wave; c.NGW = c.G * NWAVES; c.lds = (LAS unsigned char*)lds_raw; c.ws = ws;
        float* X = (float*)(ws + WS_X); bf16_t* XB = (bf16_t*)(ws + WS_XB); bf16_t* HB = (bf16_t*)(ws + WS_H); float* E1 = (float*)(ws + WS_H);
        bf16_t* PROJ = (bf16_t*)(ws + WS_PROJ); bf16_t* VT = (bf16_t*)(ws + WS_VT); bf16_t* MIX = (bf16_t*)(ws + WS_MIX);
        if (ph == 0) { prologue(ap, c);
#ifdef DUP_PROLOGUE
            prologue(ap, c);
#endif
            continue; }
        const int l = (ph - 1) / 14; int s = (ph - 1) % 14;
        if (s == 5) { gla_scan_phase(c); continue; }
        if (s > 5) --s;
        unsigned char* wl = ws + WS_W + (size_t)l * WL_SIZE;
        const float* lng = ap->in[18] + (size_t)l * 4 * DM; const float* lnb = ap->in[19] + (size_t)l * 4 * DM;
        const float* xsrc = (l == 0 && s <= 1) ? ap->in[0] : X;
        if (s == 0 || s == 8) {
            pg8::Gemm g{XB, (const bf16_t*)(wl + (s == 0 ? WL_GU1 : WL_GU2)), MTOK, 2 * FF, DM}; pg8::StaticOrder S; S.init(MTOK, 2 * FF, c.G, c.bid);
            pg8::EpiSwiGLU E{HB};
            pg8::gemm_phase<pg8::EpiSwiGLU, pg8::StaticOrder, true, true>(c.lds, g, S, E, c.tid);
#ifdef DUP_GU
            if (s == 0) pg8::gemm_phase<pg8::EpiSwiGLU, pg8::StaticOrder, true, true>(c.lds, g, S, E, c.tid);
#endif
        } else if (s == 1 || s == 9) {
            pg8::Gemm g{HB, (const bf16_t*)(wl + (s == 1 ? WL_D1 : WL_D2)), MTOK, DM, FF}; pg8::StaticOrder S; S.init(MTOK, DM, c.G, c.bid);
            pg8::EpiResid E{xsrc, X, ALPHA, 0.5f};
            pg8::gemm_phase<pg8::EpiResid, pg8::StaticOrder, false, true>(c.lds, g, S, E, c.tid);
        } else if (s == 2 || s == 7 || s == 10 || s == 12) {
            const int which = (s == 2) ? 0 : (s == 7) ? 1 : (s == 10) ? 2 : 3;
            const bool final_ln = (l == DEPTH - 1 && s == 12);
            ln_phase(c, X, final_ln ? ap->out : X, final_ln ? nullptr : XB, lng + which * DM, lnb + which * DM);
        } else if (s == 3) {
            { pg8::Gemm g{XB, (const bf16_t*)(wl + WL_IN), MTOK, PROJW, DM}; pg8::StaticOrder S; S.init(MTOK, PROJW, c.G, c.bid);
              pg8::EpiProj E{PROJ, (const float*)(ws + WS_R128), (const float*)(ws + WS_R64)};
              pg8::gemm_phase<pg8::EpiProj, pg8::StaticOrder, true, true>(c.lds, g, S, E, c.tid);
#ifdef DUP_IN
              pg8::gemm_phase<pg8::EpiProj, pg8::StaticOrder, true, true>(c.lds, g, S, E, c.tid);
#endif
            }
            { pg8::Gemm g{(const bf16_t*)(wl + WL_V), XB, DM, MTOK, DM}; pg8::StaticOrder S; S.init(DM, MTOK, c.G, c.bid);
              pg8::EpiVt E{VT};
              pg8::gemm_phase<pg8::EpiVt, pg8::StaticOrder, false, true>(c.lds, g, S, E, c.tid); }
            gg_phase(c, XB, (const bf16_t*)(wl + WL_GG), (float*)(ws + WS_GG));
        } else if (s == 4) {
            post_phase(c, ap, l);
#ifdef DUP_POST
            post_phase(c, ap, l);
#endif
        } else if (s == 5) {
            attn_phase(c, ap, l, 1 + 16 * l);
#ifdef DUP_ATTN
            attn_phase(c, ap, l, 9 + 16 * l);
#endif
        } else if (s == 6) {
            pg8::Gemm g{MIX, (const bf16_t*)(wl + WL_OUT), MTOK, DM, DM}; pg8::StaticOrder S; S.init(MTOK, DM, c.G, c.bid);
            pg8::EpiResid E{X, X, ALPHA, 1.0f};
            pg8::gemm_phase<pg8::EpiResid, pg8::StaticOrder, false, true>(c.lds, g, S, E, c.tid);
        } else if (s == 11) {
            { pg8::Gemm g{(const bf16_t*)(ws + WS_PB) + (size_t)l * MTOK * PLE, (const bf16_t*)(wl + WL_PE), MTOK, DM, PLE}; pg8::StaticOrder S; S.init(MTOK, DM, c.G, c.bid);
              pg8::EpiF32 E{E1};
              pg8::gemm_phase<pg8::EpiF32, pg8::StaticOrder, false, true>(c.lds, g, S, E, c.tid); }
            { pg8::Gemm g{XB, (const bf16_t*)(wl + WL_PG), MTOK, DM, DM}; pg8::StaticOrder S; S.init(MTOK, DM, c.G, c.bid);
              pg8::EpiGate E{X, X, E1, ALPHA};
              pg8::gemm_phase<pg8::EpiGate, pg8::StaticOrder, false, true>(c.lds, g, S, E, c.tid); }
        }
    }
}

extern "C" void kernel_launch(void* const* d_in, const int* in_sizes, int n_in, void* d_out, int out_size, void* d_ws, size_t ws_size, hipStream_t stream) {
    static int grid = 0;
    if (grid == 0) {
        if (n_in != 20 || in_sizes[0] != MTOK * DM || out_size != MTOK * DM || ws_size < WS_END) {
            fprintf(stderr, "kernel_launch: unexpected shapes (n_in %d, in0 %d, out %d, ws %zu need %zu)\n", n_in, n_in > 0 ? in_sizes[0] : -1, out_size, ws_size, (size_t)WS_END); grid = -1; return; }
        int dev = 0, cus = 0, per_cu = 0;
        hipGetDevice(&dev); hipDeviceGetAttribute(&cus, hipDeviceAttributeMultiprocessorCount, dev);
        hipFuncSetAttribute((const void*)fwd_megakernel, hipFuncAttributeMaxDynamicSharedMemorySize, LDS_BYTES);
        hipOccupancyMaxActiveBlocksPerMultiprocessor(&per_cu, (const void*)fwd_megakernel, NTHREADS, LDS_BYTES);
        if (per_cu < 1) { fprintf(stderr, "kernel_launch: occupancy query says %d blocks per CU\n", per_cu); per_cu = 1; }
        (void)hipGetLastError();
        grid = cus * per_cu;
        fprintf(stderr, "kernel_launch: grid %d (cus %d x %d)\n", grid, cus, per_cu);
    }
    if (grid < 0) return;
    hipMemsetAsync((char*)d_ws + WS_CTL, 0, 1 * MiB, stream);
    Args a{};
    for (int i = 0; i < 20; ++i) a.in[i] = (const float*)d_in[i];
    a.out = (float*)d_out; a.ws = (unsigned char*)d_ws; a.ph_lo = 0; a.ph_hi = 29; a.use_sync = 1; a.pad = 0;
    void* kargs[] = {&a};
    hipError_t e = hipLaunchCooperativeKernel((const void*)fwd_megakernel, dim3(grid), dim3(NTHREADS), kargs, LDS_BYTES, stream);
    if (e != hipSuccess) fprintf(stderr, "cooperative launch failed: %s (grid %d)\n", hipGetErrorString(e), grid);
}
```

Measured before the change: 4.221 ms.

## Defer LN apply into GEMM epilogues, relayout K/V tiles, overlap weight conversion

LayerNorm phases now only compute per-row stats; normalization is applied inside the following residual and gate GEMM epilogues. This removes a full f32 write and re-read of X per LN. The projection and V epilogues also write K and V directly in an attention-friendly tiled layout, and the activation row stride is padded. Part of the prologue weight conversion and the PLE GEMM are moved onto the idle half of the grid during the FFN gate/up GEMM. The phase-duplication debug macros are replaced by a runtime mask, and the grid.sync after the prologue is replaced by the XCD barrier. The changes are spread across many phases and add workspace and complexity, with risk to correctness of the layouts.

```diff
diff --git a/kernel.hip b/kernel.hip
--- a/kernel.hip
+++ b/kernel.hip
@@ -14,7 +14,7 @@
 typedef unsigned u32x4 __attribute__((ext_vector_type(4)));
 
 constexpr int NB = 4, SEQ = 2048, DM = 2048, MTOK = NB * SEQ, FF = 5632, DIN = 6160, PLE = 256, DEPTH = 2;
-constexpr int PROJW = 4096;
+constexpr int PROJW = 4096, PROJP = 4160, VTP = 8256;
 constexpr int C_DQ = 0, C_DK = 768, C_MQ = 1536, C_MK = 2304, C_GQ = 3072, C_GK = 3328, C_GR = 3584;
 constexpr int W_DQ = 0, W_DK = 768, W_DV = 1536, W_GQ = 2304, W_GK = 2560, W_GV = 2816, W_GR = 3328, W_GG = 3840, W_MQ = 3856, W_MK = 4624, W_MV = 5392;
 constexpr float LN_EPS = 1e-5f;
@@ -30,8 +30,8 @@
 constexpr size_t WS_XB = WS_X + 64 * MiB;
 constexpr size_t WS_H = WS_XB + 32 * MiB;
 constexpr size_t WS_PROJ = WS_H + 88 * MiB;
-constexpr size_t WS_VT = WS_PROJ + 64 * MiB;
-constexpr size_t WS_MIX = WS_VT + 32 * MiB;
+constexpr size_t WS_VT = WS_PROJ + 66 * MiB;
+constexpr size_t WS_MIX = WS_VT + 33 * MiB;
 constexpr size_t WS_PB = WS_MIX + 32 * MiB;
 constexpr size_t WS_R128 = WS_PB + 8 * MiB;
 constexpr size_t WS_R64 = WS_R128 + 4 * MiB;
@@ -44,11 +44,16 @@
 constexpr size_t WS_OI = WS_KM + 1 * MiB;
 constexpr size_t WS_DST = WS_OI + 16 * MiB;
 constexpr size_t WS_SBT = WS_DST + 16 * MiB;
-constexpr size_t WS_END = WS_SBT + 8 * MiB;
+constexpr size_t WS_KFD = WS_SBT + 8 * MiB;
+constexpr size_t WS_KFM = WS_KFD + 12 * MiB;
+constexpr size_t WS_END = WS_KFM + 12 * MiB;
 
 constexpr int LDS_BYTES = 147456;
 constexpr int NWAVES = 8, NTHREADS = 512;
 
+__device__ __forceinline__ size_t vf_block(int b, int u, int tile) { return (size_t)((b * 16 + u) * 64 + tile) * 4096; }
+__device__ __forceinline__ size_t kfd_block(int b, int sk, int tile) { return (size_t)((b * 12 + sk) * 64 + tile) * 2048; }
+__device__ __forceinline__ size_t kfm_block(int b, int hd, int tile) { return (size_t)((b * 6 + hd) * 64 + tile) * 4096; }
 __device__ __forceinline__ float bf2f(bf16_t b) { return __uint_as_float(((unsigned)b) << 16); }
 __device__ __forceinline__ float bflo(unsigned w) { return __uint_as_float(w << 16); }
 __device__ __forceinline__ float bfhi(unsigned w) { return __uint_as_float(w & 0xffff0000u); }
@@ -232,17 +237,27 @@
 };
 struct EpiResid {
     static constexpr bool PERM = false;
-    const float* src; float* dst; float alpha, beta;
+    const float* src; float* dst; float alpha, beta; const float* stats; const float* g; const float* b;
     __device__ __forceinline__ void operator()(AccRef acc, const Unit& u, int wr, int wc, int fr, int fq) const {
         const int row0 = u.pm * BM + wr * 64 + fr, col0 = u.pn * BM + wc * 32 + 4 * fq;
+        f32x4 gv[2][2], bv[2][2];
+        if (stats) {
+#pragma unroll
+            for (int bj = 0; bj < 2; ++bj)
+#pragma unroll
+                for (int n = 0; n < 2; ++n) { gv[bj][n] = *(const f32x4*)(g + col0 + bj * HALF + n * 16); bv[bj][n] = *(const f32x4*)(b + col0 + bj * HALF + n * 16); }
+        }
 #pragma unroll
         for (int ai = 0; ai < 2; ++ai)
 #pragma unroll
-            for (int m = 0; m < 4; ++m) { const size_t ro = (size_t)(row0 + ai * HALF + m * 16) * DM + col0;
+            for (int m = 0; m < 4; ++m) { const int row = row0 + ai * HALF + m * 16; const size_t ro = (size_t)row * DM + col0;
+                f32x2 st = {0.f, 1.f}; if (stats) st = *(const f32x2*)(stats + 2 * row);
 #pragma unroll
                 for (int bj = 0; bj < 2; ++bj)
 #pragma unroll
-                    for (int n = 0; n < 2; ++n) { const f32x4 xv = *(const f32x4*)(src + ro + bj * HALF + n * 16); *(f32x4*)(dst + ro + bj * HALF + n * 16) = xv * alpha + acc[ai][bj][m][n] * beta; } }
+                    for (int n = 0; n < 2; ++n) { f32x4 xv = *(const f32x4*)(src + ro + bj * HALF + n * 16);
+                        if (stats) xv = (xv - st.x) * st.y * gv[bj][n] + bv[bj][n];
+                        *(f32x4*)(dst + ro + bj * HALF + n * 16) = xv * alpha + acc[ai][bj][m][n] * beta; } }
     }
 };
 struct EpiF32 {
@@ -262,39 +277,47 @@
 };
 struct EpiGate {
     static constexpr bool PERM = false;
-    const float* src; float* dst; const float* E1; float alpha;
+    const float* src; float* dst; const float* E1; float alpha; const float* stats; const float* g; const float* b;
     __device__ __forceinline__ void operator()(AccRef acc, const Unit& u, int wr, int wc, int fr, int fq) const {
         const int row0 = u.pm * BM + wr * 64 + fr, col0 = u.pn * BM + wc * 32 + 4 * fq;
+        f32x4 gv[2][2], bv[2][2];
+#pragma unroll
+        for (int bj = 0; bj < 2; ++bj)
+#pragma unroll
+            for (int n = 0; n < 2; ++n) { gv[bj][n] = *(const f32x4*)(g + col0 + bj * HALF + n * 16); bv[bj][n] = *(const f32x4*)(b + col0 + bj * HALF + n * 16); }
 #pragma unroll
         for (int ai = 0; ai < 2; ++ai)
 #pragma unroll
-            for (int m = 0; m < 4; ++m) { const size_t ro = (size_t)(row0 + ai * HALF + m * 16) * DM + col0;
+            for (int m = 0; m < 4; ++m) { const int row = row0 + ai * HALF + m * 16; const size_t ro = (size_t)row * DM + col0;
+                const f32x2 st = *(const f32x2*)(stats + 2 * row);
 #pragma unroll
                 for (int bj = 0; bj < 2; ++bj)
 #pragma unroll
-                    for (int n = 0; n < 2; ++n) { const size_t o = ro + bj * HALF + n * 16; const f32x4 xv = *(const f32x4*)(src + o), ev = *(const f32x4*)(E1 + o); const f32x4 a = acc[ai][bj][m][n];
+                    for (int n = 0; n < 2; ++n) { const size_t o = ro + bj * HALF + n * 16; const f32x4 ev = *(const f32x4*)(E1 + o); const f32x4 a = acc[ai][bj][m][n];
+                        const f32x4 xv = (*(const f32x4*)(src + o) - st.x) * st.y * gv[bj][n] + bv[bj][n];
                         f32x4 r; r.x = xv.x * alpha + ev.x * fsigmoid(a.x); r.y = xv.y * alpha + ev.y * fsigmoid(a.y); r.z = xv.z * alpha + ev.z * fsigmoid(a.z); r.w = xv.w * alpha + ev.w * fsigmoid(a.w);
                         *(f32x4*)(dst + o) = r; } }
     }
 };
 struct EpiVt {
     static constexpr bool PERM = false;
-    bf16_t* VT;
+    bf16_t* VF;
     __device__ __forceinline__ void operator()(AccRef acc, const Unit& u, int wr, int wc, int fr, int fq) const {
-        const int row0 = u.pm * BM + wr * 64 + fr, col0 = u.pn * BM + wc * 32 + 8 * (fq & 1) + 4 * (fq >> 1);
+        const int row0 = u.pm * BM + wr * 64 + fr;
 #pragma unroll
         for (int ai = 0; ai < 2; ++ai)
 #pragma unroll
-            for (int m = 0; m < 4; ++m) { bf16_t* rp = VT + (size_t)(row0 + ai * HALF + m * 16) * MTOK + col0;
-#pragma unroll
-                for (int bj = 0; bj < 2; ++bj)
-#pragma unroll
-                    for (int n = 0; n < 2; ++n) { const f32x4 a = acc[ai][bj][m][n]; u32x2 w; w.x = pk_bf16(a.x, a.y); w.y = pk_bf16(a.z, a.w); *(u32x2*)(rp + bj * HALF + n * 16) = w; } }
+            for (int m = 0; m < 4; ++m) { const int row = row0 + ai * HALF + m * 16, uu = row >> 7, t = (row >> 5) & 3, r = row & 31;
+#pragma unroll
+                for (int bj = 0; bj < 2; ++bj) { const int T = u.pn * 8 + bj * 4 + wc, bb = T >> 6, tile = T & 63;
+                    bf16_t* bp = VF + vf_block(bb, uu, tile) + (size_t)(t * 2) * 512 + ((fq & 1) * 32 + r) * 8 + 4 * (fq >> 1);
+#pragma unroll
+                    for (int n = 0; n < 2; ++n) { const f32x4 a = acc[ai][bj][m][n]; u32x2 w; w.x = pk_bf16(a.x, a.y); w.y = pk_bf16(a.z, a.w); *(u32x2*)(bp + n * 512) = w; } } }
     }
 };
 struct EpiProj {
     static constexpr bool PERM = true;
-    bf16_t* P; const float* rope128; const float* rope64;
+    bf16_t* P; const float* rope128; const float* rope64; bf16_t* KFD; bf16_t* KFM;
     __device__ __forceinline__ void operator()(AccRef acc, const Unit& u, int wr, int wc, int fr, int fq) const {
         const int pn = u.pn, row0 = u.pm * BM + wr * 64 + fr;
         if (pn < 12) {
@@ -314,15 +337,20 @@
 #pragma unroll
                         for (int e = 0; e < 2; ++e) { const int idx = 2 * q + e; const float a = acc[ai][0][m][idx >> 2][idx & 3], b = acc[ai][1][m][idx >> 2][idx & 3];
                             const float c = e ? cs.z : cs.x, s = e ? cs.w : cs.y; o1[idx] = (a * c - b * s) * sc; o2[idx] = (b * c + a * s) * sc; } }
-                    bf16_t* rp = P + (size_t)row * PROJW + col1;
-                    u32x4 w; w.x = pk_bf16(o1[0], o1[1]); w.y = pk_bf16(o1[2], o1[3]); w.z = pk_bf16(o1[4], o1[5]); w.w = pk_bf16(o1[6], o1[7]); *(u32x4*)rp = w;
-                    w.x = pk_bf16(o2[0], o2[1]); w.y = pk_bf16(o2[2], o2[3]); w.z = pk_bf16(o2[4], o2[5]); w.w = pk_bf16(o2[6], o2[7]); *(u32x4*)(rp + half) = w; }
+                    bf16_t* rp = P + (size_t)row * PROJP + col1;
+                    u32x4 w1, w2; w1.x = pk_bf16(o1[0], o1[1]); w1.y = pk_bf16(o1[2], o1[3]); w1.z = pk_bf16(o1[4], o1[5]); w1.w = pk_bf16(o1[6], o1[7]);
+                    w2.x = pk_bf16(o2[0], o2[1]); w2.y = pk_bf16(o2[2], o2[3]); w2.z = pk_bf16(o2[4], o2[5]); w2.w = pk_bf16(o2[6], o2[7]);
+                    if (g == 0 || !isdiff) { *(u32x4*)rp = w1; *(u32x4*)(rp + half) = w2; }
+                    if (g == 1) {
+                        const int bb = row >> 11, tile = (row >> 5) & 63, lslot = ((fq & 1) * 32 + (row & 31)) * 8;
+                        if (isdiff) { bf16_t* kp = KFD + kfd_block(bb, tg * 4 + wc, tile) + lslot; const int ks = fq >> 1; *(u32x4*)(kp + ks * 512) = w1; *(u32x4*)(kp + (ks + 2) * 512) = w2; }
+                        else { bf16_t* kp = KFM + kfm_block(bb, tg * 2 + (wc >> 1), tile) + lslot; const int ks = 2 * (wc & 1) + (fq >> 1); *(u32x4*)(kp + ks * 512) = w1; *(u32x4*)(kp + (ks + 4) * 512) = w2; } } }
         } else {
             const int col0 = C_GQ + (pn - 12) * 256 + wc * 32 + 8 * fq;
 #pragma unroll
             for (int ai = 0; ai < 2; ++ai)
 #pragma unroll
-                for (int m = 0; m < 4; ++m) { bf16_t* rp = P + (size_t)(row0 + ai * HALF + m * 16) * PROJW + col0;
+                for (int m = 0; m < 4; ++m) { bf16_t* rp = P + (size_t)(row0 + ai * HALF + m * 16) * PROJP + col0;
 #pragma unroll
                     for (int bj = 0; bj < 2; ++bj) { const f32x4 v0 = acc[ai][bj][m][0], v1 = acc[ai][bj][m][1]; u32x4 w; w.x = pk_bf16(v0.x, v0.y); w.y = pk_bf16(v0.z, v0.w); w.z = pk_bf16(v1.x, v1.y); w.w = pk_bf16(v1.z, v1.w); *(u32x4*)(rp + bj * HALF) = w; } }
         }
@@ -336,8 +364,11 @@
 struct Ctx { int tid, lane, wave, gw, NGW, G, bid; LAS unsigned char* lds; unsigned char* ws; };
 
 __device__ __forceinline__ void transpose_item(const float* __restrict__ W, int ldw, int src_col0, bf16_t* WT, int K, int dst_row0, int k0, LAS float* scr, int lane) {
-#pragma unroll 8
-    for (int i = 0; i < 32; ++i) { const int kk = 2 * i + (lane >> 5); scr[kk * 33 + (lane & 31)] = W[(size_t)(k0 + kk) * ldw + src_col0 + (lane & 31)]; }
+    float tmp[32];
+#pragma unroll
+    for (int i = 0; i < 32; ++i) tmp[i] = __builtin_nontemporal_load(W + (size_t)(k0 + 2 * i + (lane >> 5)) * ldw + src_col0 + (lane & 31));
+#pragma unroll
+    for (int i = 0; i < 32; ++i) scr[(2 * i + (lane >> 5)) * 33 + (lane & 31)] = tmp[i];
     LDS_WAIT();
     const int c = lane & 7;
 #pragma unroll
@@ -354,33 +385,44 @@
     if (pn == 13) return W_GK + 32 * w;
     return W_GR + (pn - 14) * 256 + 32 * w;
 }
-__device__ __forceinline__ void prologue(ArgsP a, const Ctx& c) {
-    LAS float* scr = (LAS float*)(c.lds + c.wave * 16384);
-    constexpr int I_GU = 32 * 352, I_D = 88 * 64, I_IN = 32 * 128, I_SQ = 32 * 64, I_PE = 4 * 64;
-    constexpr int PER_LAYER = 2 * I_GU + 2 * I_D + I_IN + 3 * I_SQ + I_PE;
-    for (int it = c.gw; it < 2 * PER_LAYER; it += c.NGW) {
+constexpr int I_GU = 32 * 352, I_D = 88 * 64, I_IN = 32 * 128, I_SQ = 32 * 64, I_PE = 4 * 64;
+constexpr int PER_LAYER = 2 * I_GU + 2 * I_D + I_IN + 3 * I_SQ + I_PE;
+__device__ __forceinline__ int tail_cnt(int k) { return k == 0 ? 14336 : k == 1 ? 8192 : k == 2 ? 15360 : 2048; }
+__device__ __forceinline__ int tail_item(int k, int i) {
+    return k == 0 ? i : k == 1 ? 22528 + i : k == 2 ? (i < 8192 ? 14336 + i : 30720 + (i - 8192)) : 41984 + i; }
+constexpr int DEFER_LO = 37888, DEFER_PG0 = 41984, DEFER_PG1 = 44032;
+__device__ __forceinline__ void convert_item(ArgsP a, const Ctx& c, int it, LAS float* scr) {
+    {
         const int l = it / PER_LAYER; int r = it - l * PER_LAYER;
         unsigned char* wl = c.ws + WS_W + (size_t)l * WL_SIZE;
         if (r < 2 * I_GU) {
             const int second = r >= I_GU; if (second) r -= I_GU;
             const int kb = r / 352, gidx = r % 352, pn = gidx >> 3, w = gidx & 7;
             const float* src = a->in[(second ? 13 : 10) + (w >> 2)] + (size_t)l * DM * FF;
-            transpose_item(src, FF, 128 * pn + 32 * (w & 3), (bf16_t*)(wl + (second ? WL_GU2 : WL_GU1)), DM, 32 * gidx, 64 * kb, scr, c.lane); continue; }
+            transpose_item(src, FF, 128 * pn + 32 * (w & 3), (bf16_t*)(wl + (second ? WL_GU2 : WL_GU1)), DM, 32 * gidx, 64 * kb, scr, c.lane); return; }
         r -= 2 * I_GU;
         if (r < 2 * I_D) { const int second = r >= I_D; if (second) r -= I_D; const int kb = r / 64, nb = r % 64;
-            transpose_item(a->in[second ? 15 : 12] + (size_t)l * FF * DM, DM, 32 * nb, (bf16_t*)(wl + (second ? WL_D2 : WL_D1)), FF, 32 * nb, 64 * kb, scr, c.lane); continue; }
+            transpose_item(a->in[second ? 15 : 12] + (size_t)l * FF * DM, DM, 32 * nb, (bf16_t*)(wl + (second ? WL_D2 : WL_D1)), FF, 32 * nb, 64 * kb, scr, c.lane); return; }
         r -= 2 * I_D;
         if (r < I_IN) { const int kb = r / 128, gidx = r % 128;
-            transpose_item(a->in[3] + (size_t)l * DM * DIN, DIN, win_src_col(gidx), (bf16_t*)(wl + WL_IN), DM, 32 * gidx, 64 * kb, scr, c.lane); continue; }
+            transpose_item(a->in[3] + (size_t)l * DM * DIN, DIN, win_src_col(gidx), (bf16_t*)(wl + WL_IN), DM, 32 * gidx, 64 * kb, scr, c.lane); return; }
         r -= I_IN;
         if (r < I_SQ) { const int kb = r / 64, nb = r % 64, row0 = 32 * nb; const int sc = row0 < 768 ? W_DV + row0 : (row0 < 1280 ? W_GV + (row0 - 768) : W_MV + (row0 - 1280));
-            transpose_item(a->in[3] + (size_t)l * DM * DIN, DIN, sc, (bf16_t*)(wl + WL_V), DM, row0, 64 * kb, scr, c.lane); continue; }
+            transpose_item(a->in[3] + (size_t)l * DM * DIN, DIN, sc, (bf16_t*)(wl + WL_V), DM, row0, 64 * kb, scr, c.lane); return; }
         r -= I_SQ;
-        if (r < I_SQ) { const int kb = r / 64, nb = r % 64; transpose_item(a->in[4] + (size_t)l * DM * DM, DM, 32 * nb, (bf16_t*)(wl + WL_OUT), DM, 32 * nb, 64 * kb, scr, c.lane); continue; }
+        if (r < I_SQ) { const int kb = r / 64, nb = r % 64; transpose_item(a->in[4] + (size_t)l * DM * DM, DM, 32 * nb, (bf16_t*)(wl + WL_OUT), DM, 32 * nb, 64 * kb, scr, c.lane); return; }
         r -= I_SQ;
-        if (r < I_SQ) { const int kb = r / 64, nb = r % 64; transpose_item(a->in[17] + (size_t)l * DM * DM, DM, 32 * nb, (bf16_t*)(wl + WL_PG), DM, 32 * nb, 64 * kb, scr, c.lane); continue; }
+        if (r < I_SQ) { const int kb = r / 64, nb = r % 64; transpose_item(a->in[17] + (size_t)l * DM * DM, DM, 32 * nb, (bf16_t*)(wl + WL_PG), DM, 32 * nb, 64 * kb, scr, c.lane); return; }
         r -= I_SQ;
         { const int kb = r / 64, nb = r % 64; transpose_item(a->in[16] + (size_t)l * PLE * DM, DM, 32 * nb, (bf16_t*)(wl + WL_PE), PLE, 32 * nb, 64 * kb, scr, c.lane); }
+    }
+}
+__device__ __forceinline__ void prologue(ArgsP a, const Ctx& c) {
+    LAS float* scr = (LAS float*)(c.lds + c.wave * 16384);
+    constexpr int N_MID = DEFER_PG0 - DEFER_LO, N_PRO = PER_LAYER + N_MID + (PER_LAYER - DEFER_PG1);
+    for (int j = c.gw; j < N_PRO; j += c.NGW) {
+        const int it = j < PER_LAYER ? j : (j < PER_LAYER + N_MID ? PER_LAYER + DEFER_LO + (j - PER_LAYER) : PER_LAYER + DEFER_PG1 + (j - PER_LAYER - N_MID));
+        convert_item(a, c, it, scr);
     }
     { const float* x = a->in[0]; bf16_t* xb = (bf16_t*)(c.ws + WS_XB);
       for (int m = c.gw; m < MTOK; m += c.NGW) { const f32x4* xr = (const f32x4*)(x + (size_t)m * DM) + c.lane; u32x2* o = (u32x2*)(xb + (size_t)m * DM) + c.lane;
@@ -402,29 +444,36 @@
           ((bf16_t*)(c.ws + WS_W + (size_t)l * WL_SIZE + WL_GG))[rr * DM + k] = (bf16_t)(pk_bf16(a->in[3][(size_t)l * DM * DIN + (size_t)k * DIN + W_GG + rr], 0.f) & 0xffffu); } }
 }
 
-__device__ __forceinline__ void ln_phase(const Ctx& c, const float* z, float* xo, bf16_t* xbo, const float* g, const float* b) {
-    for (int m = c.gw; m < MTOK; m += c.NGW) {
-        const f32x4* zr = (const f32x4*)(z + (size_t)m * DM) + c.lane;
-        f32x4 v[8]; float s = 0.f;
-#pragma unroll
-        for (int j = 0; j < 8; ++j) { v[j] = zr[64 * j]; s += (v[j].x + v[j].y) + (v[j].z + v[j].w); }
-        const float mean = wave_sum(s) * (1.f / DM); float s2 = 0.f;
-#pragma unroll
-        for (int j = 0; j < 8; ++j) { v[j] = v[j] - mean; s2 += (v[j].x * v[j].x + v[j].y * v[j].y) + (v[j].z * v[j].z + v[j].w * v[j].w); }
-        const float rstd = 1.f / sqrtf(wave_sum(s2) * (1.f / DM) + LN_EPS);
-        f32x4* xr = (f32x4*)(xo + (size_t)m * DM) + c.lane;
-#pragma unroll
-        for (int j = 0; j < 8; ++j) { const f32x4 gv = ((const f32x4*)g)[c.lane + 64 * j], bv = ((const f32x4*)b)[c.lane + 64 * j]; const f32x4 o = v[j] * rstd * gv + bv; xr[64 * j] = o;
-            if (xbo) { u32x2 w; w.x = pk_bf16(o.x, o.y); w.y = pk_bf16(o.z, o.w); ((u32x2*)(xbo + (size_t)m * DM) + c.lane)[64 * j] = w; } }
+__device__ __forceinline__ void ln_phase(const Ctx& c, const float* z, float* xo, bf16_t* xbo, float* stats, const float* g, const float* b) {
+    for (int m = c.gw; m < MTOK; m += 2 * c.NGW) {
+        const int m1 = m + c.NGW; const bool two = m1 < MTOK;
+        const f32x4* zr0 = (const f32x4*)(z + (size_t)m * DM) + c.lane; const f32x4* zr1 = (const f32x4*)(z + (size_t)(two ? m1 : m) * DM) + c.lane;
+        f32x4 v0[8], v1[8]; float s0 = 0.f, s1 = 0.f;
+#pragma unroll
+        for (int j = 0; j < 8; ++j) { v0[j] = __builtin_nontemporal_load(zr0 + 64 * j); v1[j] = __builtin_nontemporal_load(zr1 + 64 * j); }
+#pragma unroll
+        for (int j = 0; j < 8; ++j) { s0 += (v0[j].x + v0[j].y) + (v0[j].z + v0[j].w); s1 += (v1[j].x + v1[j].y) + (v1[j].z + v1[j].w); }
+        const float mean0 = wave_sum(s0) * (1.f / DM), mean1 = wave_sum(s1) * (1.f / DM); float q0 = 0.f, q1 = 0.f;
+#pragma unroll
+        for (int j = 0; j < 8; ++j) { v0[j] = v0[j] - mean0; v1[j] = v1[j] - mean1;
+            q0 += (v0[j].x * v0[j].x + v0[j].y * v0[j].y) + (v0[j].z * v0[j].z + v0[j].w * v0[j].w); q1 += (v1[j].x * v1[j].x + v1[j].y * v1[j].y) + (v1[j].z * v1[j].z + v1[j].w * v1[j].w); }
+        const float rstd0 = 1.f / sqrtf(wave_sum(q0) * (1.f / DM) + LN_EPS), rstd1 = 1.f / sqrtf(wave_sum(q1) * (1.f / DM) + LN_EPS);
+        if (c.lane == 0) { f32x2 st = {mean0, rstd0}; *(f32x2*)(stats + 2 * m) = st; if (two) { f32x2 st1 = {mean1, rstd1}; *(f32x2*)(stats + 2 * m1) = st1; } }
+#pragma unroll
+        for (int j = 0; j < 8; ++j) { const f32x4 gv = ((const f32x4*)g)[c.lane + 64 * j], bv = ((const f32x4*)b)[c.lane + 64 * j];
+            const f32x4 o0 = v0[j] * rstd0 * gv + bv, o1 = v1[j] * rstd1 * gv + bv;
+            if (xo) { ((f32x4*)(xo + (size_t)m * DM) + c.lane)[64 * j] = o0; if (two) ((f32x4*)(xo + (size_t)m1 * DM) + c.lane)[64 * j] = o1; }
+            if (xbo) { u32x2 w; w.x = pk_bf16(o0.x, o0.y); w.y = pk_bf16(o0.z, o0.w); ((u32x2*)(xbo + (size_t)m * DM) + c.lane)[64 * j] = w;
+                if (two) { u32x2 w1; w1.x = pk_bf16(o1.x, o1.y); w1.y = pk_bf16(o1.z, o1.w); ((u32x2*)(xbo + (size_t)m1 * DM) + c.lane)[64 * j] = w1; } } }
     }
 }
 
 __device__ __forceinline__ void gg_phase(const Ctx& c, const bf16_t* xb, const bf16_t* wgg, float* gg) {
     const int row = c.lane & 15, quad = c.lane >> 4;
-    for (int t = c.gw; t < MTOK / 16; t += c.NGW) {
+    for (int t = c.wave * c.G + c.bid; t < MTOK / 16; t += c.NGW) {
         f32x4 acc = {0.f, 0.f, 0.f, 0.f};
         const bf16_t* ap = xb + (size_t)(t * 16 + row) * DM + quad * 8; const bf16_t* bp = wgg + (size_t)row * DM + quad * 8;
-#pragma unroll 8
+#pragma unroll 16
         for (int k0 = 0; k0 < DM; k0 += 32) { const bf16x8 av = *(const bf16x8*)(ap + k0), bv = *(const bf16x8*)(bp + k0); acc = __builtin_amdgcn_mfma_f32_16x16x32_bf16(av, bv, acc, 0, 0, 0); }
 #pragma unroll
         for (int j = 0; j < 4; ++j) gg[(size_t)(t * 16 + quad * 4 + j) * 16 + row] = acc[j];
@@ -454,10 +503,10 @@
                     float pre = bias;
 #pragma unroll
                     for (int q = 0; q < 4; ++q) { const f32x4 gv = gp[q]; pre += gv.x * up[4 * q] + gv.y * up[4 * q + 1] + gv.z * up[4 * q + 2] + gv.w * up[4 * q + 3]; }
-                    const float ls = fminf(pre, 0.f) - log1pf(expf(-fabsf(pre)));
+                    const float ls = -0.6931471805599453f * __builtin_amdgcn_logf(1.f + fexp2(-pre * LOG2E));
                     cum += ls * (1.f / 16.f);
-                    const float qv = bf2f(proj[(size_t)tok * PROJW + C_GQ + hh * 64 + k]), kv = bf2f(proj[(size_t)tok * PROJW + C_GK + hh * 64 + k]);
-                    const float qt = qv * expf(cum) * 0.125f, kt = kv * expf(-cum);
+                    const float qv = bf2f(proj[(size_t)tok * PROJP + C_GQ + hh * 64 + k]), kv = bf2f(proj[(size_t)tok * PROJP + C_GK + hh * 64 + k]);
+                    const float ec = fexp2(cum * LOG2E); const float qt = qv * ec * 0.125f, kt = kv * __builtin_amdgcn_rcpf(ec);
                     const bf16_t qb = (bf16_t)(pk_bf16(qt, 0.f) & 0xffffu), kb = (bf16_t)(pk_bf16(kt, 0.f) & 0xffffu);
                     QT[(rb + t) * 64 + k] = qb; KT[(rb + t) * 64 + k] = kb; kk[tt] = kb; }
                 bf16_t* dst = KTT + ((size_t)(bh * 32 + ch) * 64 + k) * 64 + (t8 >> 2) * 32;
@@ -466,7 +515,7 @@
                 *(u32x2*)(dst + (t8l >> 1) * 16 + 0 * 8 + (t8l & 1) * 4) = w0;
                 *(u32x2*)(dst + (t8l >> 1) * 16 + 1 * 8 + (t8l & 1) * 4) = w1;
             }
-            EL[(size_t)(bh * 32 + ch) * 64 + k] = expf(cum);
+            EL[(size_t)(bh * 32 + ch) * 64 + k] = fexp2(cum * LOG2E);
             asm volatile("s_waitcnt vmcnt(0)" ::: "memory");
             {
                 const int r = c.lane & 31, h = c.lane >> 5;
@@ -487,11 +536,11 @@
 #pragma unroll
                 for (int ts = 0; ts < 4; ++ts) { ka0[ts] = *(const bf16x8*)(KTTb + (size_t)r * 64 + 16 * ts + 8 * h); ka1[ts] = *(const bf16x8*)(KTTb + (size_t)(32 + r) * 64 + 16 * ts + 8 * h); }
                 float* OI = (float*)(c.ws + WS_OI) + (rb) * 128; float* DST = (float*)(c.ws + WS_DST) + (size_t)(bh * 32 + ch) * 8192;
-                const bf16_t* VTb = (const bf16_t*)(c.ws + WS_VT) + (size_t)(768 + hh * 128 + r) * MTOK + (size_t)tok0 + 8 * h;
+                const bf16_t* VTb = (const bf16_t*)(c.ws + WS_VT) + vf_block(b, 6 + hh, ch * 2) + c.lane * 8;
                 for (int sl = 0; sl < 4; ++sl) {
                     bf16x8 vb[4];
 #pragma unroll
-                    for (int ts = 0; ts < 4; ++ts) vb[ts] = *(const bf16x8*)(VTb + (size_t)(32 * sl) * MTOK + 16 * ts);
+                    for (int ts = 0; ts < 4; ++ts) vb[ts] = *(const bf16x8*)(VTb + (size_t)(ts >> 1) * 4096 + (sl * 2 + (ts & 1)) * 512);
                     f32x16 o0, o1, d0, d1;
 #pragma unroll
                     for (int i = 0; i < 16; ++i) { o0[i] = 0.f; o1[i] = 0.f; d0[i] = 0.f; d1[i] = 0.f; }
@@ -508,16 +557,32 @@
             }
         } else {
             const int t2 = task - 512, b = t2 / 48, hd = (t2 / 8) % 6, blk = t2 & 7;
-            const bf16_t* kp = proj + (size_t)(b * SEQ + blk * 256) * PROJW + C_MK + hd * 128 + 2 * c.lane;
+            const bf16_t* kp = proj + (size_t)(b * SEQ + blk * 256) * PROJP + C_MK + hd * 128 + 2 * c.lane;
             float s0 = 0.f, s1 = 0.f;
 #pragma unroll 8
-            for (int t = 0; t < 256; ++t) { const unsigned w = *(const unsigned*)(kp + (size_t)t * PROJW); s0 += bflo(w); s1 += bfhi(w); }
+            for (int t = 0; t < 256; ++t) { const unsigned w = *(const unsigned*)(kp + (size_t)t * PROJP); s0 += bflo(w); s1 += bfhi(w); }
             *(unsigned*)(KM + (size_t)((b * 6 + hd) * 8 + blk) * 128 + 2 * c.lane) = pk_bf16(s0 * (1.f / 256.f), s1 * (1.f / 256.f));
         }
     }
 }
 
-template <int DQ, bool QLDS>
+template <int OFF> __device__ __forceinline__ void gld16(bf16x8& dst, const bf16_t* p) { asm volatile("global_load_dwordx4 %0, %1, off offset:%2" : "+v"(dst) : "v"(p), "n"(OFF) : "memory"); }
+template <int NKS> __device__ __forceinline__ void issue_k(bf16x8 (&kf)[NKS], const bf16_t* kp) {
+    gld16<0>(kf[0], kp); gld16<1024>(kf[1], kp); gld16<2048>(kf[2], kp); gld16<3072>(kf[3], kp);
+    if constexpr (NKS == 8) { const bf16_t* k2 = kp + 2048; gld16<0>(kf[4], k2); gld16<1024>(kf[5], k2); gld16<2048>(kf[6], k2); gld16<3072>(kf[7], k2); }
+}
+__device__ __forceinline__ void issue_v(bf16x8 (&vf)[8], const bf16_t* vp) {
+    const bf16_t* v2 = vp + 2048;
+    gld16<0>(vf[0], vp); gld16<1024>(vf[1], vp); gld16<2048>(vf[2], vp); gld16<3072>(vf[3], vp); gld16<0>(vf[4], v2); gld16<1024>(vf[5], v2); gld16<2048>(vf[6], v2); gld16<3072>(vf[7], v2);
+}
+template <int NKS, int CNT> __device__ __forceinline__ void wait_k(bf16x8 (&kf)[NKS]) {
+    if constexpr (NKS == 4) asm volatile("s_waitcnt vmcnt(%4)" : "+v"(kf[0]), "+v"(kf[1]), "+v"(kf[2]), "+v"(kf[3]) : "n"(CNT) : "memory");
+    else asm volatile("s_waitcnt vmcnt(%8)" : "+v"(kf[0]), "+v"(kf[1]), "+v"(kf[2]), "+v"(kf[3]), "+v"(kf[4]), "+v"(kf[5]), "+v"(kf[6]), "+v"(kf[7]) : "n"(CNT) : "memory");
+}
+template <int CNT> __device__ __forceinline__ void wait_v(bf16x8 (&vf)[8]) {
+    asm volatile("s_waitcnt vmcnt(%8)" : "+v"(vf[0]), "+v"(vf[1]), "+v"(vf[2]), "+v"(vf[3]), "+v"(vf[4]), "+v"(vf[5]), "+v"(vf[6]), "+v"(vf[7]) : "n"(CNT) : "memory");
+}
+template <int DQ, bool QLDS, int KD  >
 __device__ __forceinline__ void attn_pass(const bf16_t* qrow  , const bf16_t* kbase  , const bf16_t* vbase  ,
                                           int qt, int own, unsigned selmask, int r, int h, f32x16 (&O)[4], LAS unsigned char* wlds  ) {
     constexpr int NKS = DQ / 16;
@@ -539,63 +604,64 @@
     bmask = (unsigned)__builtin_amdgcn_readfirstlane((int)bmask);
     float m = NEG_BIG, l = 0.f;
     int kt = 8 * __builtin_ctz(bmask);
-    bf16x8 kf[NKS], vf[8];
-    { const bf16_t* kp = kbase + (size_t)(kt * 32) * PROJW;
-#pragma unroll
-      for (int ks = 0; ks < NKS; ++ks) kf[ks] = *(const bf16x8*)(kp + 16 * ks);
-      const bf16_t* vp = vbase + kt * 32;
-#pragma unroll
-      for (int t = 0; t < 4; ++t) { vf[2 * t] = *(const bf16x8*)(vp + (size_t)(32 * t) * MTOK); vf[2 * t + 1] = *(const bf16x8*)(vp + (size_t)(32 * t) * MTOK + 16); } }
+    bf16x8 kfa[NKS], kfb[KD == 2 ? NKS : 1], vfa[8], vfb[8];
+#pragma unroll
+    for (int i = 0; i < NKS; ++i) { kfa[i] = (bf16x8){0, 0, 0, 0, 0, 0, 0, 0}; if constexpr (KD == 2) kfb[i] = (bf16x8){0, 0, 0, 0, 0, 0, 0, 0}; }
+#pragma unroll
+    for (int i = 0; i < 8; ++i) { vfa[i] = (bf16x8){0, 0, 0, 0, 0, 0, 0, 0}; vfb[i] = (bf16x8){0, 0, 0, 0, 0, 0, 0, 0}; }
+    if constexpr (!QLDS) {
+#pragma unroll
+        for (int ks = 0; ks < NKS; ++ks) asm volatile("" : "+v"(qf[ks]));
+    }
+#define ATTN_NEXT(k) (((((k) + 1) & 7) == 0) ? ((k) + 1 + 8 * __builtin_ctz(bmask >> (((k) + 1) >> 3))) : ((k) + 1))
+#define ATTN_CLAMP(k) ((k) <= qt ? (k) : qt)
+    int k1 = ATTN_NEXT(kt);
+    asm volatile("s_waitcnt vmcnt(0)" ::: "memory");
+    if constexpr (KD == 2) {
+        issue_k<NKS>(kfa, kbase + (size_t)kt * (NKS * 512));            issue_v(vfa, vbase + (size_t)kt * 4096);
+        issue_k<NKS>(kfb, kbase + (size_t)ATTN_CLAMP(k1) * (NKS * 512)); issue_v(vfb, vbase + (size_t)ATTN_CLAMP(k1) * 4096);
+    } else {
+        issue_v(vfa, vbase + (size_t)kt * 4096); issue_k<NKS>(kfa, kbase + (size_t)kt * (NKS * 512)); issue_v(vfb, vbase + (size_t)ATTN_CLAMP(k1) * 4096);
+    }
+#define ATTN_TILE(KC, VC, TIDX, TNEXT1, TNEXT2) { \
+        const int tcur = (TIDX); const bool live = tcur <= qt; const int n = tcur >> 3; \
+        const bool vis = live && ((n >= own) || ((selmask >> n) & 1u)); \
+        f32x16 s; \
+        _Pragma("unroll") for (int i = 0; i < 16; ++i) s[i] = 0.f; \
+        wait_k<NKS, KD == 2 ? 16 + NKS : 8>(KC); \
+        if constexpr (QLDS) { \
+            LAS unsigned char* ql = wlds; asm volatile("" : "+v"(ql)); \
+            _Pragma("unroll") for (int ks = 0; ks < NKS; ++ks) { const bf16x8 qq = *(const LAS bf16x8*)(ql + ks * 1024); s = MFMA32(KC[ks], qq, s); } \
+        } else { \
+            _Pragma("unroll") for (int ks = 0; ks < NKS; ++ks) s = MFMA32(KC[ks], qf[ks], s); \
+        } \
+        if (tcur == qt) { _Pragma("unroll") for (int i = 0; i < 16; ++i) if (crow(i, h) > r) s[i] = NEG_BIG; } \
+        if (!vis) { _Pragma("unroll") for (int i = 0; i < 16; ++i) s[i] = NEG_BIG; } \
+        float mx = fmaxf(fmaxf(fmaxf(s[0], s[1]), fmaxf(s[2], s[3])), fmaxf(fmaxf(s[4], s[5]), fmaxf(s[6], s[7]))); \
+        mx = fmaxf(mx, fmaxf(fmaxf(fmaxf(s[8], s[9]), fmaxf(s[10], s[11])), fmaxf(fmaxf(s[12], s[13]), fmaxf(s[14], s[15])))); \
+        if (__ballot(mx > m + 8.f) != 0ull) { \
+            mx = fmaxf(mx, __shfl_xor(mx, 32)); \
+            const float mn = fmaxf(m, mx), alpha = fexp2(m - mn); m = mn; l *= alpha; \
+            _Pragma("unroll") for (int t = 0; t < 4; ++t) O[t] = O[t] * alpha; \
+        } \
+        issue_k<NKS>(KC, kbase + (size_t)ATTN_CLAMP(KD == 2 ? (TNEXT2) : (TNEXT1)) * (NKS * 512)); \
+        _Pragma("unroll") for (int i = 0; i < 16; ++i) s[i] = live ? fexp2(s[i] - m) : 0.f; \
+        l += ((s[0] + s[1]) + (s[2] + s[3])) + ((s[4] + s[5]) + (s[6] + s[7])) + ((s[8] + s[9]) + (s[10] + s[11])) + ((s[12] + s[13]) + (s[14] + s[15])); \
+        const bf16x8 p0 = pack8(s, 0), p1 = pack8(s, 1); \
+        wait_v<KD == 2 ? 8 + 2 * NKS : 8 + NKS>(VC); \
+        _Pragma("unroll") for (int t = 0; t < 4; ++t) { O[t] = MFMA32(VC[2 * t], p0, O[t]); O[t] = MFMA32(VC[2 * t + 1], p1, O[t]); } \
+        asm volatile("" : "+v"(O[0]), "+v"(O[1]), "+v"(O[2]), "+v"(O[3])); \
+        issue_v(VC, vbase + (size_t)ATTN_CLAMP(TNEXT2) * 4096); }
     while (kt <= qt) {
-        int nk = kt + 1;
-        if ((nk & 7) == 0) { const unsigned rem = bmask >> (nk >> 3); nk += 8 * __builtin_ctz(rem); }
-        const int pk = nk <= qt ? nk : qt;
-        const int n = kt >> 3;
-        const bool vis = (n >= own) || ((selmask >> n) & 1u);
-        f32x16 s;
-#pragma unroll
-        for (int i = 0; i < 16; ++i) s[i] = 0.f;
-        if constexpr (QLDS) {
-            LAS unsigned char* ql = wlds; asm volatile("" : "+v"(ql));
-#pragma unroll
-            for (int ks = 0; ks < NKS; ++ks) { const bf16x8 qq = *(const LAS bf16x8*)(ql + ks * 1024); s = MFMA32(kf[ks], qq, s); }
-        } else {
-#pragma unroll
-            for (int ks = 0; ks < NKS; ++ks) s = MFMA32(kf[ks], qf[ks], s);
-        }
-        __builtin_amdgcn_sched_barrier(0);
-        { const bf16_t* kp = kbase + (size_t)(pk * 32) * PROJW;
-#pragma unroll
-          for (int ks = 0; ks < NKS; ++ks) kf[ks] = *(const bf16x8*)(kp + 16 * ks); }
-        __builtin_amdgcn_sched_barrier(0);
-        if (kt == qt) {
-#pragma unroll
-            for (int i = 0; i < 16; ++i) if (crow(i, h) > r) s[i] = NEG_BIG;
-        }
-        if (!vis) {
-#pragma unroll
-            for (int i = 0; i < 16; ++i) s[i] = NEG_BIG;
-        }
-        float mx = fmaxf(fmaxf(fmaxf(s[0], s[1]), fmaxf(s[2], s[3])), fmaxf(fmaxf(s[4], s[5]), fmaxf(s[6], s[7])));
-        mx = fmaxf(mx, fmaxf(fmaxf(fmaxf(s[8], s[9]), fmaxf(s[10], s[11])), fmaxf(fmaxf(s[12], s[13]), fmaxf(s[14], s[15]))));
-        if (__ballot(mx > m + 8.f) != 0ull) {
-            mx = fmaxf(mx, __shfl_xor(mx, 32));
-            const float mn = fmaxf(m, mx), alpha = fexp2(m - mn); m = mn; l *= alpha;
-#pragma unroll
-            for (int t = 0; t < 4; ++t) O[t] = O[t] * alpha;
-        }
-#pragma unroll
-        for (int i = 0; i < 16; ++i) s[i] = fexp2(s[i] - m);
-        l += ((s[0] + s[1]) + (s[2] + s[3])) + ((s[4] + s[5]) + (s[6] + s[7])) + ((s[8] + s[9]) + (s[10] + s[11])) + ((s[12] + s[13]) + (s[14] + s[15]));
-        const bf16x8 p0 = pack8(s, 0), p1 = pack8(s, 1);
-#pragma unroll
-        for (int t = 0; t < 4; ++t) { O[t] = MFMA32(vf[2 * t], p0, O[t]); O[t] = MFMA32(vf[2 * t + 1], p1, O[t]); }
-        __builtin_amdgcn_sched_barrier(0);
-        { const bf16_t* vp = vbase + pk * 32;
-#pragma unroll
-          for (int t = 0; t < 4; ++t) { vf[2 * t] = *(const bf16x8*)(vp + (size_t)(32 * t) * MTOK); vf[2 * t + 1] = *(const bf16x8*)(vp + (size_t)(32 * t) * MTOK + 16); } }
-        kt = nk;
-    }
+        const int k2 = ATTN_NEXT(k1), k3 = ATTN_NEXT(k2);
+        if constexpr (KD == 2) { ATTN_TILE(kfa, vfa, kt, k1, k2) ATTN_TILE(kfb, vfb, k1, k2, k3) }
+        else { ATTN_TILE(kfa, vfa, kt, k1, k2) ATTN_TILE(kfa, vfb, k1, k2, k3) }
+        kt = k2; k1 = k3;
+    }
+#undef ATTN_TILE
+#undef ATTN_NEXT
+#undef ATTN_CLAMP
+    asm volatile("s_waitcnt vmcnt(0)" : "+v"(kfa[0]), "+v"(vfa[0]), "+v"(vfb[0]) :: "memory");
     l += __shfl_xor(l, 32);
     const float inv = 1.f / l;
 #pragma unroll
@@ -617,29 +683,28 @@
     const float lam_init = 0.8f - 0.6f * expf(-0.3f * (float)l);
     const float lam = expf(d1) - expf(d2) + lam_init;
     const size_t tokq = (size_t)b * SEQ + qt * 32 + r;
-    const bf16_t* kb = proj + ((size_t)b * SEQ + r) * PROJW + C_DK + hd * 128 + 8 * h;
-    const bf16_t* vb = VT + (size_t)(hd * 128 + r) * MTOK + (size_t)b * SEQ + 8 * h;
+    const bf16_t* kb = (const bf16_t*)(c.ws + WS_KFD) + kfd_block(b, hd * 2, 0) + c.lane * 8;
+    const bf16_t* vb = VT + vf_block(b, hd, 0) + c.lane * 8;
     f32x16 O1[4];
     LAS unsigned char* wl = c.lds + c.wave * 16384 + c.lane * 16;
     {
         f32x16 O2[4];
-        attn_pass<64, false>(proj + tokq * PROJW + C_DQ + hd * 128 + 64 + 8 * h, kb + 64, vb, qt, 0, 0u, r, h, O2, wl);
+        attn_pass<64, true, 2>(proj + tokq * PROJP + C_DQ + hd * 128 + 64 + 8 * h, kb + (size_t)64 * 2048, vb, qt, 0, 0u, r, h, O2, wl);
 #pragma unroll
         for (int t = 0; t < 4; ++t)
 #pragma unroll
-            for (int q = 0; q < 4; ++q) { f32x4 v; v.x = O2[t][4 * q]; v.y = O2[t][4 * q + 1]; v.z = O2[t][4 * q + 2]; v.w = O2[t][4 * q + 3]; *(LAS f32x4*)(wl + (t * 4 + q) * 1024) = v; }
-    }
-    attn_pass<64, false>(proj + tokq * PROJW + C_DQ + hd * 128 + 8 * h, kb, vb, qt, 0, 0u, r, h, O1, wl);
+            for (int hf = 0; hf < 2; ++hf) { u32x4 w; w.x = pk_bf16(O2[t][8 * hf], O2[t][8 * hf + 1]); w.y = pk_bf16(O2[t][8 * hf + 2], O2[t][8 * hf + 3]); w.z = pk_bf16(O2[t][8 * hf + 4], O2[t][8 * hf + 5]); w.w = pk_bf16(O2[t][8 * hf + 6], O2[t][8 * hf + 7]);
+                *(LAS u32x4*)(wl + 8192 + (t * 2 + hf) * 1024) = w; }
+    }
+    attn_pass<64, true, 2>(proj + tokq * PROJP + C_DQ + hd * 128 + 8 * h, kb, vb, qt, 0, 0u, r, h, O1, wl);
     float ss = 0.f;
 #pragma unroll
     for (int t = 0; t < 4; ++t)
 #pragma unroll
-        for (int q = 0; q < 4; ++q) { const f32x4 o2 = *(const LAS f32x4*)(wl + (t * 4 + q) * 1024);
-            float v;
-            v = O1[t][4 * q] - lam * o2.x; O1[t][4 * q] = v; ss += v * v;
-            v = O1[t][4 * q + 1] - lam * o2.y; O1[t][4 * q + 1] = v; ss += v * v;
-            v = O1[t][4 * q + 2] - lam * o2.z; O1[t][4 * q + 2] = v; ss += v * v;
-            v = O1[t][4 * q + 3] - lam * o2.w; O1[t][4 * q + 3] = v; ss += v * v; }
+        for (int hf = 0; hf < 2; ++hf) { const u32x4 w = *(const LAS u32x4*)(wl + 8192 + (t * 2 + hf) * 1024);
+            const float o2[8] = {bflo(w.x), bfhi(w.x), bflo(w.y), bfhi(w.y), bflo(w.z), bfhi(w.z), bflo(w.w), bfhi(w.w)};
+#pragma unroll
+            for (int e = 0; e < 8; ++e) { const float v = O1[t][8 * hf + e] - lam * o2[e]; O1[t][8 * hf + e] = v; ss += v * v; } }
     ss += __shfl_xor(ss, 32);
     const float rs = (1.f - lam_init) / sqrtf(ss * (1.f / 128.f) + LN_EPS);
     const float* gn = a->in[6] + (size_t)l * 128 + 4 * h;
@@ -656,7 +721,7 @@
     const bf16_t* proj = (const bf16_t*)(c.ws + WS_PROJ); const bf16_t* VT = (const bf16_t*)(c.ws + WS_VT); bf16_t* mix = (bf16_t*)(c.ws + WS_MIX);
     const bf16_t* KM = (const bf16_t*)(c.ws + WS_KM) + (size_t)(b * 6 + hd) * 8 * 128;
     const size_t tokq = (size_t)b * SEQ + qt * 32 + r;
-    const bf16_t* qrow = proj + tokq * PROJW + C_MQ + hd * 128 + 8 * h;
+    const bf16_t* qrow = proj + tokq * PROJP + C_MQ + hd * 128 + 8 * h;
     const int own = qt >> 3;
     unsigned selmask = 0u;
     if (own > 3) {
@@ -676,7 +741,7 @@
             if (n < own && rank < 3) selmask |= 1u << n; }
     } else selmask = 0xffu;
     f32x16 O[4];
-    attn_pass<128, true>(qrow, proj + ((size_t)b * SEQ + r) * PROJW + C_MK + hd * 128 + 8 * h, VT + (size_t)(1280 + hd * 128 + r) * MTOK + (size_t)b * SEQ + 8 * h, qt, own, selmask, r, h, O, c.lds + c.wave * 16384 + c.lane * 16);
+    attn_pass<128, true, 1>(qrow, (const bf16_t*)(c.ws + WS_KFM) + kfm_block(b, hd, 0) + c.lane * 8, VT + vf_block(b, 10 + hd, 0) + c.lane * 8, qt, own, selmask, r, h, O, c.lds + c.wave * 16384 + c.lane * 16);
     store_o(mix + tokq * DM + 1280 + hd * 128 + 4 * h, O);
 }
 
@@ -721,7 +786,7 @@
         ss += __shfl_xor(ss, 32);
         const float rs = 1.f / sqrtf(ss * (1.f / 128.f) + LN_EPS);
         const size_t tok = (size_t)b * SEQ + ch * 64 + 32 * it + r;
-        const bf16_t* gp = proj + tok * PROJW + C_GR + hh * 128 + 4 * h; bf16_t* mp = mix + tok * DM + 768 + hh * 128 + 4 * h;
+        const bf16_t* gp = proj + tok * PROJP + C_GR + hh * 128 + 4 * h; bf16_t* mp = mix + tok * DM + 768 + hh * 128 + 4 * h;
 #pragma unroll
         for (int dt = 0; dt < 4; ++dt)
 #pragma unroll
@@ -744,9 +809,11 @@
             if (c.lane == 0) t = (int)atomicAdd(ctr, 1u);
             t = __builtin_amdgcn_readfirstlane(t);
             if (t >= 448) break;
-            if (t >= 384) { const int f = (t - 384) * 8 + q; gla_final_task(c, a, l, f >> 5, f & 31); continue; }
+            Ctx ct = c; { int ln = c.lane; asm volatile("" : "+v"(ln)); ct.lane = ln; }
+            int ll = l; asm volatile("" : "+s"(ll));
+            if (t >= 384) { const int f = (t - 384) * 8 + q; gla_final_task(ct, a, ll, f >> 5, f & 31); continue; }
             const int grp = t / 192, u = t % 192, qt = 63 - u / 3, j = grp * 3 + u % 3, hh48 = j * 8 + q;
-            if (hh48 < 24) diff_task(c, a, l, hh48, qt); else moba_task(c, hh48 - 24, qt);
+            if (hh48 < 24) diff_task(ct, a, ll, hh48, qt); else moba_task(ct, hh48 - 24, qt);
         }
     }
 }
@@ -808,7 +875,7 @@
     extern __shared__ __attribute__((aligned(16))) unsigned char lds_raw[];
     cg::grid_group grid = cg::this_grid();
     ArgsP ap0 = (ArgsP)__builtin_amdgcn_kernarg_segment_ptr();
-    const int ph_lo = ap0->ph_lo, ph_hi = ap0->ph_hi, use_sync = ap0->use_sync;
+    const int ph_lo = ap0->ph_lo, ph_hi = ap0->ph_hi, use_sync = ap0->use_sync, dup_mask = ap0->pad;
     {
         volatile LAS unsigned* st0 = (volatile LAS unsigned*)((LAS unsigned char*)lds_raw + 131072 + 512);
         if (threadIdx.x == 0) { st0[0] = 0u; st0[1] = 0u; (void)xb_add((unsigned*)(ap0->ws + WS_CTL) + 4096 + XB_XCNT(xb_xcc_id()), 1u); }
@@ -816,9 +883,11 @@
     }
     for (int ph = ph_lo; ph < ph_hi; ++ph) {
         if (ph > ph_lo && use_sync) {
-            if (ph == ph_lo + 1) grid.sync();
+            if (use_sync == 2) grid.sync();
             else xcd_barrier((unsigned*)(ap0->ws + WS_CTL) + 4096, (volatile LAS unsigned*)((LAS unsigned char*)lds_raw + 131072 + 512), gridDim.x);
         }
+        const int ptype = (ph == 0) ? 15 : (ph - 1) % 14, nrep = 1 + ((dup_mask >> ptype) & 1);
+        for (int rep = 0; rep < nrep; ++rep) {
         ArgsP ap = ap0; asm volatile("" : "+s"(ap));
         int tid_ = threadIdx.x; asm volatile("" : "+v"(tid_));
         unsigned char* ws = ap->ws;
@@ -826,11 +895,8 @@
         Ctx c; c.tid = tid_; c.lane = c.tid & 63; c.wave = __builtin_amdgcn_readfirstlane(c.tid >> 6); c.G = G_; c.bid = bid_;
         c.gw = c.bid * NWAVES + c.wave; c.NGW = c.G * NWAVES; c.lds = (LAS unsigned char*)lds_raw; c.ws = ws;
         float* X = (float*)(ws + WS_X); bf16_t* XB = (bf16_t*)(ws + WS_XB); bf16_t* HB = (bf16_t*)(ws + WS_H); float* E1 = (float*)(ws + WS_H);
-        bf16_t* PROJ = (bf16_t*)(ws + WS_PROJ); bf16_t* VT = (bf16_t*)(ws + WS_VT); bf16_t* MIX = (bf16_t*)(ws + WS_MIX);
+        bf16_t* PROJ = (bf16_t*)(ws + WS_PROJ); bf16_t* VT = (bf16_t*)(ws + WS_VT); bf16_t* MIX = (bf16_t*)(ws + WS_MIX); float* STATS = (float*)(ws + WS_GG + 512 * 1024);
         if (ph == 0) { prologue(ap, c);
-#ifdef DUP_PROLOGUE
-            prologue(ap, c);
-#endif
             continue; }
         const int l = (ph - 1) / 14; int s = (ph - 1) % 14;
         if (s == 5) { gla_scan_phase(c); continue; }
@@ -842,24 +908,33 @@
             pg8::Gemm g{XB, (const bf16_t*)(wl + (s == 0 ? WL_GU1 : WL_GU2)), MTOK, 2 * FF, DM}; pg8::StaticOrder S; S.init(MTOK, 2 * FF, c.G, c.bid);
             pg8::EpiSwiGLU E{HB};
             pg8::gemm_phase<pg8::EpiSwiGLU, pg8::StaticOrder, true, true>(c.lds, g, S, E, c.tid);
-#ifdef DUP_GU
-            if (s == 0) pg8::gemm_phase<pg8::EpiSwiGLU, pg8::StaticOrder, true, true>(c.lds, g, S, E, c.tid);
-#endif
+            const int half0 = c.G / 2;
+            if (c.bid >= half0) {
+                if (s == 8) {
+                    pg8::Gemm g2{(const bf16_t*)(ws + WS_PB) + (size_t)l * MTOK * PLE, (const bf16_t*)(wl + WL_PE), MTOK, DM, PLE}; pg8::StaticOrder S2; S2.init(MTOK, DM, c.G - half0, c.bid - half0);
+                    pg8::EpiF32 E2{(float*)PROJ};
+                    pg8::gemm_phase<pg8::EpiF32, pg8::StaticOrder, false, true>(c.lds, g2, S2, E2, c.tid);
+                }
+                {
+                    const int tk = 2 * l + (s == 8 ? 1 : 0), cnt = tail_cnt(tk);
+                    LAS float* scr = (LAS float*)(c.lds + c.wave * 16384);
+                    for (int it = (c.bid - half0) * NWAVES + c.wave; it < cnt; it += (c.G - half0) * NWAVES) convert_item(ap, c, PER_LAYER + tail_item(tk, it), scr);
+                }
+            }
         } else if (s == 1 || s == 9) {
             pg8::Gemm g{HB, (const bf16_t*)(wl + (s == 1 ? WL_D1 : WL_D2)), MTOK, DM, FF}; pg8::StaticOrder S; S.init(MTOK, DM, c.G, c.bid);
-            pg8::EpiResid E{xsrc, X, ALPHA, 0.5f};
+            const bool raw = (l == 0 && s == 1);
+            const float* pg_ = (s == 1) ? (ap->in[18] + (size_t)((l - 1) * 4 + 3) * DM) : (lng + 1 * DM); const float* pb_ = (s == 1) ? (ap->in[19] + (size_t)((l - 1) * 4 + 3) * DM) : (lnb + 1 * DM);
+            pg8::EpiResid E{xsrc, X, ALPHA, 0.5f, raw ? nullptr : STATS, pg_, pb_};
             pg8::gemm_phase<pg8::EpiResid, pg8::StaticOrder, false, true>(c.lds, g, S, E, c.tid);
         } else if (s == 2 || s == 7 || s == 10 || s == 12) {
             const int which = (s == 2) ? 0 : (s == 7) ? 1 : (s == 10) ? 2 : 3;
             const bool final_ln = (l == DEPTH - 1 && s == 12);
-            ln_phase(c, X, final_ln ? ap->out : X, final_ln ? nullptr : XB, lng + which * DM, lnb + which * DM);
+            ln_phase(c, X, final_ln ? ap->out : nullptr, final_ln ? nullptr : XB, STATS, lng + which * DM, lnb + which * DM);
         } else if (s == 3) {
             { pg8::Gemm g{XB, (const bf16_t*)(wl + WL_IN), MTOK, PROJW, DM}; pg8::StaticOrder S; S.init(MTOK, PROJW, c.G, c.bid);
-              pg8::EpiProj E{PROJ, (const float*)(ws + WS_R128), (const float*)(ws + WS_R64)};
+              pg8::EpiProj E{PROJ, (const float*)(ws + WS_R128), (const float*)(ws + WS_R64), (bf16_t*)(ws + WS_KFD), (bf16_t*)(ws + WS_KFM)};
               pg8::gemm_phase<pg8::EpiProj, pg8::StaticOrder, true, true>(c.lds, g, S, E, c.tid);
-#ifdef DUP_IN
-              pg8::gemm_phase<pg8::EpiProj, pg8::StaticOrder, true, true>(c.lds, g, S, E, c.tid);
-#endif
             }
             { pg8::Gemm g{(const bf16_t*)(wl + WL_V), XB, DM, MTOK, DM}; pg8::StaticOrder S; S.init(DM, MTOK, c.G, c.bid);
               pg8::EpiVt E{VT};
@@ -867,25 +942,17 @@
             gg_phase(c, XB, (const bf16_t*)(wl + WL_GG), (float*)(ws + WS_GG));
         } else if (s == 4) {
             post_phase(c, ap, l);
-#ifdef DUP_POST
-            post_phase(c, ap, l);
-#endif
         } else if (s == 5) {
-            attn_phase(c, ap, l, 1 + 16 * l);
-#ifdef DUP_ATTN
-            attn_phase(c, ap, l, 9 + 16 * l);
-#endif
+            attn_phase(c, ap, l, 1 + 16 * l + 8 * rep);
         } else if (s == 6) {
             pg8::Gemm g{MIX, (const bf16_t*)(wl + WL_OUT), MTOK, DM, DM}; pg8::StaticOrder S; S.init(MTOK, DM, c.G, c.bid);
-            pg8::EpiResid E{X, X, ALPHA, 1.0f};
+            pg8::EpiResid E{X, X, ALPHA, 1.0f, STATS, lng, lnb};
             pg8::gemm_phase<pg8::EpiResid, pg8::StaticOrder, false, true>(c.lds, g, S, E, c.tid);
         } else if (s == 11) {
-            { pg8::Gemm g{(const bf16_t*)(ws + WS_PB) + (size_t)l * MTOK * PLE, (const bf16_t*)(wl + WL_PE), MTOK, DM, PLE}; pg8::StaticOrder S; S.init(MTOK, DM, c.G, c.bid);
-              pg8::EpiF32 E{E1};
-              pg8::gemm_phase<pg8::EpiF32, pg8::StaticOrder, false, true>(c.lds, g, S, E, c.tid); }
             { pg8::Gemm g{XB, (const bf16_t*)(wl + WL_PG), MTOK, DM, DM}; pg8::StaticOrder S; S.init(MTOK, DM, c.G, c.bid);
-              pg8::EpiGate E{X, X, E1, ALPHA};
+              pg8::EpiGate E{X, X, (const float*)PROJ, ALPHA, STATS, lng + 2 * DM, lnb + 2 * DM};
               pg8::gemm_phase<pg8::EpiGate, pg8::StaticOrder, false, true>(c.lds, g, S, E, c.tid); }
+        }
         }
     }
 }
@@ -908,7 +975,11 @@
     hipMemsetAsync((char*)d_ws + WS_CTL, 0, 1 * MiB, stream);
     Args a{};
     for (int i = 0; i < 20; ++i) a.in[i] = (const float*)d_in[i];
-    a.out = (float*)d_out; a.ws = (unsigned char*)d_ws; a.ph_lo = 0; a.ph_hi = 29; a.use_sync = 1; a.pad = 0;
+    a.out = (float*)d_out; a.ws = (unsigned char*)d_ws; a.ph_lo = 0; a.ph_hi = 29; a.use_sync = 1;
+#ifndef DUP_MASK
+#define DUP_MASK 0
+#endif
+    a.pad = DUP_MASK;
     void* kargs[] = {&a};
     hipError_t e = hipLaunchCooperativeKernel((const void*)fwd_megakernel, dim3(grid), dim3(NTHREADS), kargs, LDS_BYTES, stream);
     if (e != hipSuccess) fprintf(stderr, "cooperative launch failed: %s (grid %d)\n", hipGetErrorString(e), grid);
```

Result: faster. 3.581 ms (-15.2%).
